# Performance work log

Hardware: AMD Instinct MI355X
Metric: run time of the kernel (lower is better)

The kernel has to match this reference:

```python
"""Hybrid bidirectional diffusion / flow-matching backbone: one inference step for two request groups that share the same weights.

Trunk: DEPTH layers. Every layer has three adaLN-modulated pre-RMSNorm sub-layers:
  half-step SwiGLU FFN (residual weight 1/2) -> token mixing -> half-step SwiGLU FFN (residual weight 1/2).
Even layers mix with A (2-D neighbourhood attention, 8 heads) || B (multi-head latent attention, 8 heads).
Odd layers mix with C (bidirectional chunkwise mLSTM, 4 heads) || D (GQA with qk-RMSNorm and 2-D axial rotary, 8q/2kv heads).
Each mixing sub-layer uses one combined input projection (columns partitioned among the two mixers) and one output projection.
Context tokens are an un-noised prefix: modulated by c_ctx, read only context; latent tokens read latent + all context.

Inputs:
  x_prompt      (BATCH, SEQ, D_MODEL)                     context tokens of new requests (group i)
  x_sample      (DEC_BATCH, DEC_SEQ, D_MODEL)             noisy latent tokens, grid rows = DEC_SEQ // GRID_W (group ii)
  cache_a_k     (DEC_BATCH, N_EVEN, PAST_LEN, HA, DH_A)   context keys of mixer A
  cache_a_v     (DEC_BATCH, N_EVEN, PAST_LEN, HA, DH_A)   context values of mixer A
  cache_b_ckv   (DEC_BATCH, N_EVEN, PAST_LEN, KV_RANK)    normalised compressed KV latent of mixer B
  cache_b_krope (DEC_BATCH, N_EVEN, PAST_LEN, ROPE_B)     decoupled (position-free) rotary key of mixer B
  cache_d_k     (DEC_BATCH, N_ODD, PAST_LEN, HKV_D, DH_D) RMS-normalised context keys of mixer D
  cache_d_v     (DEC_BATCH, N_ODD, PAST_LEN, HKV_D, DH_D) context values of mixer D
  state_c_C     (DEC_BATCH, N_ODD, 2, HC, DV_C, DQK_C)    final context mLSTM matrix memory per direction
  state_c_n     (DEC_BATCH, N_ODD, 2, HC, DQK_C)          final context mLSTM normaliser per direction
  state_c_m     (DEC_BATCH, N_ODD, 2, HC)                 final context mLSTM stabiliser per direction
  c             (DEC_BATCH, D_MODEL)                      conditioning vectors of the denoising requests
  c_ctx         (D_MODEL,)                                learned context modulation vector
  followed by the weights.
Output tuple:
  (y_prompt (BATCH, SEQ, D_MODEL), y_sample (DEC_BATCH, DEC_SEQ, D_MODEL),
   new_a_k (BATCH, N_EVEN, SEQ, HA, DH_A), new_a_v (BATCH, N_EVEN, SEQ, HA, DH_A),
   new_b_ckv (BATCH, N_EVEN, SEQ, KV_RANK), new_b_krope (BATCH, N_EVEN, SEQ, ROPE_B),
   new_d_k (BATCH, N_ODD, SEQ, HKV_D, DH_D), new_d_v (BATCH, N_ODD, SEQ, HKV_D, DH_D),
   new_c_C (BATCH, N_ODD, 2, HC, DV_C, DQK_C), new_c_n (BATCH, N_ODD, 2, HC, DQK_C), new_c_m (BATCH, N_ODD, 2, HC))
"""
import math, functools
import jax, jax.numpy as jnp
from jax import lax
import numpy as np

D_MODEL = 1024
BATCH = 16
SEQ = 256
DEPTH = 4
DEC_BATCH = 2
DEC_SEQ = 1024
PAST_LEN = 512

GRID_W = 64
N_EVEN = (DEPTH + 1) // 2
N_ODD = DEPTH // 2
D_MIX = D_MODEL
FFN_DIM = 2816
N_MOD = 9
NORM_EPS = 1e-6
ROPE_THETA = 10000.0
Q_BLOCK = 128
FORGET_BIAS = 3.0
HA = 8
DH_A = 64
WIN_R = 8
WIN_C = 16
HB = 8
NOPE_B = 64
ROPE_B = 32
VDIM_B = 64
Q_RANK = 768
KV_RANK = 256
HC = 4
DQK_C = 64
DV_C = 128
CHUNK = 64
HD = 8
HKV_D = 2
DH_D = 64
E_IN = 3 * HA * DH_A + Q_RANK + KV_RANK + ROPE_B
O_IN = 2 * HC * DQK_C + 2 * HC * DV_C + 4 * HC + HD * DH_D + 2 * HKV_D * DH_D


def rms_norm(x, g):
    xf = x.astype(jnp.float32)
    y = xf * lax.rsqrt(jnp.mean(xf * xf, axis=-1, keepdims=True) + NORM_EPS)
    return (y * g.astype(jnp.float32)).astype(x.dtype)


def split_cols(p, sizes):
    cuts = [int(s) for s in np.cumsum(sizes)[:-1]]
    return jnp.split(p, cuts, axis=-1)


def modulation(cond, w, b):
    return (jax.nn.silu(cond) @ w + b)[:, None, :]


def swiglu(h, w_in, w_out):
    g, u = jnp.split(h @ w_in, 2, axis=-1)
    return (jax.nn.silu(g) * u) @ w_out


def _rotate(x, pos):
    half = x.shape[-1] // 2
    freqs = ROPE_THETA ** (-jnp.arange(half, dtype=jnp.float32) / half)
    ang = pos.astype(jnp.float32)[:, None] * freqs[None, :]
    cos = jnp.cos(ang)[None, :, None, :]
    sin = jnp.sin(ang)[None, :, None, :]
    xf = x.astype(jnp.float32)
    x1, x2 = xf[..., :half], xf[..., half:]
    return jnp.concatenate([x1 * cos - x2 * sin, x2 * cos + x1 * sin], axis=-1).astype(x.dtype)


def axial_rope(x):
    t = jnp.arange(x.shape[1])
    d = x.shape[-1] // 2
    return jnp.concatenate([_rotate(x[..., :d], t // GRID_W), _rotate(x[..., d:], t % GRID_W)], axis=-1)


def block_attention(q, k, v):
    B, T, H, dk = q.shape
    Hk = k.shape[2]
    G = H // Hk
    dv = v.shape[-1]
    scale = dk ** -0.5
    nb = T // Q_BLOCK
    qb = q.reshape(B, nb, Q_BLOCK, Hk, G, dk).swapaxes(0, 1)

    def one_block(q_blk):
        s = jnp.einsum('bqngd,bsnd->bngqs', q_blk, k).astype(jnp.float32) * scale
        p = jax.nn.softmax(s, axis=-1).astype(v.dtype)
        return jnp.einsum('bngqs,bsnd->bqngd', p, v)

    o = lax.map(one_block, qb)
    return o.swapaxes(0, 1).reshape(B, T, H, dv)


def neighbourhood_attention(q, k, v, k_ctx, v_ctx, rpb):
    B, T, H, dh = q.shape
    rows = T // GRID_W
    wr = min(WIN_R, rows)
    scale = dh ** -0.5
    qg = q.reshape(B, rows, GRID_W, H, dh).swapaxes(0, 1)
    kg = k.reshape(B, rows, GRID_W, H, dh)
    vg = v.reshape(B, rows, GRID_W, H, dh)
    r = jnp.arange(rows)
    rs = jnp.clip(r - wr // 2, 0, rows - wr)
    col = jnp.arange(GRID_W)
    cs = jnp.clip(col - WIN_C // 2, 0, GRID_W - WIN_C)
    col_ok = (col[None, :] >= cs[:, None]) & (col[None, :] < cs[:, None] + WIN_C)
    co_idx = jnp.clip(col[None, :] - col[:, None], 1 - WIN_C, WIN_C - 1) + (WIN_C - 1)
    ro = jnp.arange(wr)
    n_band = wr * GRID_W

    def row_block(args):
        q_r, r_i, s_i = args
        kb = lax.dynamic_slice_in_dim(kg, s_i, wr, axis=1)
        vb = lax.dynamic_slice_in_dim(vg, s_i, wr, axis=1)
        ro_idx = s_i + ro - r_i + (WIN_R - 1)
        bias = rpb[:, ro_idx[None, :, None], co_idx[:, None, :]]
        s_band = jnp.einsum('bqhd,bwkhd->bhqwk', q_r, kb).astype(jnp.float32) * scale + bias.astype(jnp.float32)
        s_band = jnp.where(col_ok[:, None, :], s_band, -jnp.inf)
        s_ctx = jnp.einsum('bqhd,blhd->bhql', q_r, k_ctx).astype(jnp.float32) * scale
        s = jnp.concatenate([s_band.reshape(B, H, GRID_W, n_band), s_ctx], axis=-1)
        p = jax.nn.softmax(s, axis=-1).astype(v.dtype)
        p_band = p[..., :n_band].reshape(B, H, GRID_W, wr, GRID_W)
        return (jnp.einsum('bhqwk,bwkhd->bqhd', p_band, vb)
                + jnp.einsum('bhql,blhd->bqhd', p[..., n_band:], v_ctx))

    o = lax.map(row_block, (qg, r, rs))
    return o.swapaxes(0, 1).reshape(B, T, H, dh)


def mlstm_chunked(q, k, v, ig, lf, C0, n0, m0):
    f32 = jnp.float32
    B, T, H, dk = q.shape
    dv = v.shape[-1]
    nc = T // CHUNK

    def chunks(a):
        return a.astype(f32).reshape((B, nc, CHUNK) + a.shape[2:]).swapaxes(0, 1)

    causal = jnp.tril(jnp.ones((CHUNK, CHUNK), dtype=bool))

    def step(carry, inp):
        C, n, m = carry
        qc, kc, vc, ic, fc = inp
        b = jnp.cumsum(fc, axis=1).swapaxes(1, 2)
        it = ic.swapaxes(1, 2)
        log_d = jnp.where(causal, b[..., :, None] - b[..., None, :] + it[..., None, :], -jnp.inf)
        inter = b + m[..., None]
        m_t = jnp.maximum(inter, jnp.max(log_d, axis=-1))
        s = jnp.einsum('blhd,bshd->bhls', qc, kc) * jnp.exp(log_d - m_t[..., None])
        w0 = jnp.exp(inter - m_t)
        num = jnp.einsum('bhls,bshv->bhlv', s, vc) + w0[..., None] * jnp.einsum('blhd,bhvd->bhlv', qc, C)
        den = jnp.sum(s, axis=-1) + w0 * jnp.einsum('blhd,bhd->bhl', qc, n)
        h = num / jnp.maximum(jnp.abs(den), jnp.exp(-m_t))[..., None]
        b_last = b[..., -1]
        g = b_last[..., None] - b + it
        m_new = jnp.maximum(b_last + m, jnp.max(g, axis=-1))
        wg = jnp.exp(g - m_new[..., None])
        decay = jnp.exp(b_last + m - m_new)
        C_new = decay[..., None, None] * C + jnp.einsum('bhs,bshv,bshd->bhvd', wg, vc, kc)
        n_new = decay[..., None] * n + jnp.einsum('bhs,bshd->bhd', wg, kc)
        return (C_new, n_new, m_new), h.swapaxes(1, 2)

    xs = (chunks(q), chunks(k), chunks(v), chunks(ig), chunks(lf))
    (C, n, m), hs = lax.scan(step, (C0.astype(f32), n0.astype(f32), m0.astype(f32)), xs)
    return hs.swapaxes(0, 1).reshape(B, T, H, dv), C, n, m


def mlstm_bidir(q, k, v, gates, gate_bias, C0, n0, m0):
    g = gates.astype(jnp.float32) + gate_bias.astype(jnp.float32)
    flip = lambda a: jnp.flip(a, axis=1)
    h_f, C_f, n_f, m_f = mlstm_chunked(q, k, v, g[:, :, 0], jax.nn.log_sigmoid(g[:, :, 1]),
                                       C0[:, 0], n0[:, 0], m0[:, 0])
    h_b, C_b, n_b, m_b = mlstm_chunked(flip(q), flip(k), flip(v), flip(g[:, :, 2]),
                                       flip(jax.nn.log_sigmoid(g[:, :, 3])), C0[:, 1], n0[:, 1], m0[:, 1])
    return h_f + flip(h_b), jnp.stack([C_f, C_b], axis=1), jnp.stack([n_f, n_b], axis=1), jnp.stack([m_f, m_b], axis=1)


def mla_keys(k_nope, k_rope):
    B, S = k_nope.shape[0], k_nope.shape[1]
    return jnp.concatenate([k_nope, jnp.broadcast_to(k_rope, (B, S, HB, ROPE_B)).astype(k_nope.dtype)], axis=-1)


def even_mixer(h, w_in, w_out, rpb, q_norm, wq_up, kv_norm, wkv_up, ctx):
    B, T, _ = h.shape
    aq, ak, av, cq, ckv, krope = split_cols(h @ w_in, [HA * DH_A] * 3 + [Q_RANK, KV_RANK, ROPE_B])
    aq, ak, av = [t.reshape(B, T, HA, DH_A) for t in (aq, ak, av)]
    qb = (rms_norm(cq, q_norm) @ wq_up).reshape(B, T, HB, NOPE_B + ROPE_B)
    ckv = rms_norm(ckv, kv_norm)
    kvb = (ckv @ wkv_up).reshape(B, T, HB, NOPE_B + VDIM_B)
    if ctx is None:
        oa = block_attention(aq, ak, av)
        kb = mla_keys(kvb[..., :NOPE_B], krope[:, :, None, :])
        ob = block_attention(qb, kb, kvb[..., NOPE_B:])
        new = (ak, av, ckv, krope)
    else:
        c_ak, c_av, c_ckv, c_krope = ctx
        L = c_ckv.shape[1]
        oa = neighbourhood_attention(aq, ak, av, c_ak, c_av, rpb)
        qb = jnp.concatenate([qb[..., :NOPE_B], axial_rope(qb[..., NOPE_B:])], axis=-1)
        kb_lat = mla_keys(kvb[..., :NOPE_B], axial_rope(krope[:, :, None, :]))
        c_kv = (c_ckv @ wkv_up).reshape(B, L, HB, NOPE_B + VDIM_B)
        kb_ctx = mla_keys(c_kv[..., :NOPE_B], c_krope[:, :, None, :])
        ob = block_attention(qb, jnp.concatenate([kb_lat, kb_ctx], axis=1),
                             jnp.concatenate([kvb[..., NOPE_B:], c_kv[..., NOPE_B:]], axis=1))
        new = None
    out = jnp.concatenate([oa.reshape(B, T, HA * DH_A), ob.reshape(B, T, HB * VDIM_B)], axis=-1) @ w_out
    return out, new


def odd_mixer(h, w_in, w_out, gate_bias, out_norm, q_norm, k_norm, ctx):
    B, T, _ = h.shape
    cq, ck, cv, co, cg, dq, dk, dv = split_cols(
        h @ w_in, [HC * DQK_C, HC * DQK_C, HC * DV_C, HC * DV_C, 4 * HC, HD * DH_D, HKV_D * DH_D, HKV_D * DH_D])
    cq = cq.reshape(B, T, HC, DQK_C)
    ck = ck.reshape(B, T, HC, DQK_C) * (DQK_C ** -0.5)
    cv = cv.reshape(B, T, HC, DV_C)
    cg = cg.reshape(B, T, 4, HC)
    dq = rms_norm(dq.reshape(B, T, HD, DH_D), q_norm)
    dk = rms_norm(dk.reshape(B, T, HKV_D, DH_D), k_norm)
    dv = dv.reshape(B, T, HKV_D, DH_D)
    if ctx is None:
        C0 = jnp.zeros((B, 2, HC, DV_C, DQK_C), jnp.float32)
        n0 = jnp.zeros((B, 2, HC, DQK_C), jnp.float32)
        m0 = jnp.zeros((B, 2, HC), jnp.float32)
        od = block_attention(dq, dk, dv)
    else:
        c_dk, c_dv, C0, n0, m0 = ctx
        od = block_attention(axial_rope(dq), jnp.concatenate([axial_rope(dk), c_dk], axis=1),
                             jnp.concatenate([dv, c_dv], axis=1))
    hc, C, n, m = mlstm_bidir(cq, ck, cv, cg, gate_bias, C0, n0, m0)
    hc = (jax.nn.sigmoid(co.reshape(B, T, HC, DV_C).astype(jnp.float32)) * rms_norm(hc, out_norm)).astype(h.dtype)
    out = jnp.concatenate([hc.reshape(B, T, HC * DV_C), od.reshape(B, T, HD * DH_D)], axis=-1) @ w_out
    new = (dk, dv, C, n, m) if ctx is None else None
    return out, new


def layer(x, mod, norm_g, ffn_in, ffn_out, mixer):
    sh1, sc1, g1, sh2, sc2, g2, sh3, sc3, g3 = jnp.split(mod, N_MOD, axis=-1)
    x = x + 0.5 * g1 * swiglu(rms_norm(x, norm_g[0]) * (1 + sc1) + sh1, ffn_in[0], ffn_out[0])
    mix, new = mixer(rms_norm(x, norm_g[1]) * (1 + sc2) + sh2)
    x = x + g2 * mix
    x = x + 0.5 * g3 * swiglu(rms_norm(x, norm_g[2]) * (1 + sc3) + sh3, ffn_in[1], ffn_out[1])
    return x, new


def setup_inputs(seed: int = 0) -> dict:
    key = jax.random.key(seed)
    ks = iter(jax.random.split(key, 40))

    def nrm(shape, s=1.0):
        return s * jax.random.normal(next(ks), shape, jnp.float32)

    D = D_MODEL
    gate_center = jnp.array([0.0, FORGET_BIAS, 0.0, FORGET_BIAS], jnp.float32)[None, :, None]
    return {
        'x_prompt': nrm((BATCH, SEQ, D)),
        'x_sample': nrm((DEC_BATCH, DEC_SEQ, D)),
        'cache_a_k': nrm((DEC_BATCH, N_EVEN, PAST_LEN, HA, DH_A)),
        'cache_a_v': nrm((DEC_BATCH, N_EVEN, PAST_LEN, HA, DH_A)),
        'cache_b_ckv': nrm((DEC_BATCH, N_EVEN, PAST_LEN, KV_RANK)),
        'cache_b_krope': nrm((DEC_BATCH, N_EVEN, PAST_LEN, ROPE_B)),
        'cache_d_k': nrm((DEC_BATCH, N_ODD, PAST_LEN, HKV_D, DH_D)),
        'cache_d_v': nrm((DEC_BATCH, N_ODD, PAST_LEN, HKV_D, DH_D)),
        'state_c_C': nrm((DEC_BATCH, N_ODD, 2, HC, DV_C, DQK_C), 0.1),
        'state_c_n': nrm((DEC_BATCH, N_ODD, 2, HC, DQK_C), 0.1),
        'state_c_m': nrm((DEC_BATCH, N_ODD, 2, HC), 0.5),
        'c': nrm((DEC_BATCH, D)),
        'c_ctx': nrm((D,)),
        'w_mod': nrm((DEPTH, D, N_MOD * D), 0.5 * D ** -0.5),
        'b_mod': nrm((DEPTH, N_MOD * D), 0.01),
        'norm_g': 1.0 + nrm((DEPTH, 3, D), 0.02),
        'ffn_in': nrm((DEPTH, 2, D, 2 * FFN_DIM), D ** -0.5),
        'ffn_out': nrm((DEPTH, 2, FFN_DIM, D), FFN_DIM ** -0.5),
        'w_in_even': nrm((N_EVEN, D, E_IN), D ** -0.5),
        'w_in_odd': nrm((N_ODD, D, O_IN), D ** -0.5),
        'w_out': nrm((DEPTH, D_MIX, D), D_MIX ** -0.5),
        'a_rpb': nrm((N_EVEN, HA, 2 * WIN_R - 1, 2 * WIN_C - 1), 0.1),
        'b_q_norm': 1.0 + nrm((N_EVEN, Q_RANK), 0.02),
        'b_wq_up': nrm((N_EVEN, Q_RANK, HB * (NOPE_B + ROPE_B)), Q_RANK ** -0.5),
        'b_kv_norm': 1.0 + nrm((N_EVEN, KV_RANK), 0.02),
        'b_wkv_up': nrm((N_EVEN, KV_RANK, HB * (NOPE_B + VDIM_B)), KV_RANK ** -0.5),
        'c_gate_bias': gate_center + nrm((N_ODD, 4, HC), 0.1),
        'c_out_norm': 1.0 + nrm((N_ODD, HC, DV_C), 0.02),
        'd_q_norm': 1.0 + nrm((N_ODD, DH_D), 0.02),
        'd_k_norm': 1.0 + nrm((N_ODD, DH_D), 0.02),
        'final_norm': 1.0 + nrm((D,), 0.02),
    }


def reference(x_prompt, x_sample, cache_a_k, cache_a_v, cache_b_ckv, cache_b_krope, cache_d_k, cache_d_v,
              state_c_C, state_c_n, state_c_m, c, c_ctx, w_mod, b_mod, norm_g, ffn_in, ffn_out,
              w_in_even, w_in_odd, w_out, a_rpb, b_q_norm, b_wq_up, b_kv_norm, b_wkv_up,
              c_gate_bias, c_out_norm, d_q_norm, d_k_norm, final_norm):
    xp = x_prompt
    xs = x_sample
    even_new = []
    odd_new = []
    for l in range(DEPTH):
        m_ctx = modulation(c_ctx[None, :], w_mod[l], b_mod[l])
        m_lat = modulation(c, w_mod[l], b_mod[l])
        if l % 2 == 0:
            e = l // 2
            mixer = functools.partial(even_mixer, w_in=w_in_even[e], w_out=w_out[l], rpb=a_rpb[e],
                                      q_norm=b_q_norm[e], wq_up=b_wq_up[e], kv_norm=b_kv_norm[e],
                                      wkv_up=b_wkv_up[e])
            ctx_cache = (cache_a_k[:, e], cache_a_v[:, e], cache_b_ckv[:, e], cache_b_krope[:, e])
            xp, new = layer(xp, m_ctx, norm_g[l], ffn_in[l], ffn_out[l], functools.partial(mixer, ctx=None))
            xs, _ = layer(xs, m_lat, norm_g[l], ffn_in[l], ffn_out[l], functools.partial(mixer, ctx=ctx_cache))
            even_new.append(new)
        else:
            o = l // 2
            mixer = functools.partial(odd_mixer, w_in=w_in_odd[o], w_out=w_out[l], gate_bias=c_gate_bias[o],
                                      out_norm=c_out_norm[o], q_norm=d_q_norm[o], k_norm=d_k_norm[o])
            ctx_cache = (cache_d_k[:, o], cache_d_v[:, o], state_c_C[:, o], state_c_n[:, o], state_c_m[:, o])
            xp, new = layer(xp, m_ctx, norm_g[l], ffn_in[l], ffn_out[l], functools.partial(mixer, ctx=None))
            xs, _ = layer(xs, m_lat, norm_g[l], ffn_in[l], ffn_out[l], functools.partial(mixer, ctx=ctx_cache))
            odd_new.append(new)
    y_prompt = rms_norm(xp, final_norm)
    y_sample = rms_norm(xs, final_norm)
    new_a_k = jnp.stack([t[0] for t in even_new], axis=1)
    new_a_v = jnp.stack([t[1] for t in even_new], axis=1)
    new_b_ckv = jnp.stack([t[2] for t in even_new], axis=1)
    new_b_krope = jnp.stack([t[3] for t in even_new], axis=1)
    new_d_k = jnp.stack([t[0] for t in odd_new], axis=1)
    new_d_v = jnp.stack([t[1] for t in odd_new], axis=1)
    new_c_C = jnp.stack([t[2] for t in odd_new], axis=1)
    new_c_n = jnp.stack([t[3] for t in odd_new], axis=1)
    new_c_m = jnp.stack([t[4] for t in odd_new], axis=1)
    return (y_prompt, y_sample, new_a_k, new_a_v, new_b_ckv, new_b_krope, new_d_k, new_d_v, new_c_C, new_c_n, new_c_m)
```

## Files before the change

kernel.hip:

```cpp
#include <hip/hip_runtime.h>
#include <hip/hip_cooperative_groups.h>
#include <cstdio>
#include <cstdint>
namespace cg = cooperative_groups;

#ifndef MULTI
#define MULTI 0
#endif

typedef unsigned short u16;
typedef __attribute__((ext_vector_type(8))) short bf16x8;
typedef __attribute__((ext_vector_type(4))) short s16x4;
typedef __attribute__((ext_vector_type(4))) float f32x4;
typedef __attribute__((ext_vector_type(4))) unsigned int u32x4;

#define NTOK 6144
#define NPR 4096
#define LDS_BYTES 77824
#define NPHASE 54
#define EPS 1e-6f

struct Params {
  const float *x_prompt, *x_sample, *cache_a_k, *cache_a_v, *cache_b_ckv, *cache_b_krope, *cache_d_k, *cache_d_v;
  const float *state_C, *state_n, *state_m, *c, *c_ctx, *w_mod, *b_mod, *norm_g, *ffn_in, *ffn_out;
  const float *w_in_even, *w_in_odd, *w_out, *a_rpb, *b_q_norm, *b_wq_up, *b_kv_norm, *b_wkv_up;
  const float *c_gate_bias, *c_out_norm, *d_q_norm, *d_k_norm, *final_norm;
  float* out;
  u16 *wt_ffn_in, *wt_ffn_out, *wt_in_e, *wt_in_o, *wt_out, *wt_qup, *wt_kvup;
  float *mod, *x, *proj, *qb, *dC, *dn, *dm, *cp, *np, *mp;
  u16 *xn, *h, *mix, *qa, *ka, *kactx, *vta_p, *vta_s, *kb, *vtb_p, *vtb_s, *cqn, *ckvn, *cctxn, *kd, *vtd_p, *vtd_s;
  unsigned* bar;
  int ph0, ph1;
};

typedef const __attribute__((address_space(4))) Params& PRM;
#define O_YP 0
#define O_YS 4194304
#define O_AK 6291456
#define O_AV 10485760
#define O_CKV 14680064
#define O_KR 16777216
#define O_DK 17039360
#define O_DV 18087936
#define O_CC 19136512
#define O_CN 21233664
#define O_CM 21250048

__device__ __forceinline__ int get_tid() { int t = threadIdx.x; asm volatile("" : "+v"(t)); return t; }
__device__ __forceinline__ int get_bid() { int t = blockIdx.x; asm volatile("" : "+s"(t)); return t; }
typedef __attribute__((ext_vector_type(2))) __bf16 bf16x2_t;
typedef __attribute__((ext_vector_type(2))) float f32x2_t;
__device__ __forceinline__ unsigned pack2(float a, float b) {
  f32x2_t v = {a, b};
  bf16x2_t r = __builtin_convertvector(v, bf16x2_t);
  return __builtin_bit_cast(unsigned, r);
}
__device__ __forceinline__ u16 f2bf(float f) { return (u16)(pack2(f, 0.f) & 0xffffu); }
__device__ __forceinline__ float wsum(float v) {
#pragma unroll
  for (int o = 32; o; o >>= 1) v += __shfl_xor(v, o);
  return v;
}
__device__ __forceinline__ float wmaxr(float v) {
#pragma unroll
  for (int o = 32; o; o >>= 1) v = fmaxf(v, __shfl_xor(v, o));
  return v;
}
__device__ __forceinline__ float silu_f(float x) { return x / (1.f + __expf(-x)); }
__device__ __forceinline__ float sigmoid_f(float x) { return 1.f / (1.f + __expf(-x)); }
__device__ __forceinline__ float logsig_f(float x) { return fminf(x, 0.f) - __logf(1.f + __expf(-fabsf(x))); }
__device__ __forceinline__ void sincos_r(float a, float& s, float& c) {
  float n = rintf(a * 0.15915494309f);
  float r = fmaf(-n, 6.2831855f, a);
  r = fmaf(-n, -1.7484555e-7f, r);
  s = __sinf(r); c = __cosf(r);
}
__device__ __forceinline__ int grp_of(int m) { return m < NPR ? 0 : 1 + ((m - NPR) >> 10); }
__device__ __forceinline__ int keyrow(int m) { return m < NPR ? m : NPR + ((m - NPR) >> 10) * 1536 + ((m - NPR) & 1023); }
__device__ __forceinline__ f32x4 mfma16(bf16x8 a, bf16x8 b, f32x4 c) { return __builtin_amdgcn_mfma_f32_16x16x32_bf16(a, b, c, 0, 0, 0); }

#define XB_TMO      128
#define XB_XCNT(j)  (256  + 64 * (j))
#define XB_XSUB(j)  (1280 + 64 * (j))
#define XB_XGEN(j)  (2304 + 64 * (j))
#define XB_TOP      3328
#define XB_TOPGEN   3392
#define XCD_BAR_WORDS 3456
#define XB_SPIN_CAP (1u << 18)
#define LAS __attribute__((address_space(3)))

__device__ __forceinline__ unsigned xb_ld(unsigned* p)              { return __hip_atomic_load(p, __ATOMIC_RELAXED, __HIP_MEMORY_SCOPE_AGENT); }
__device__ __forceinline__ unsigned xb_add(unsigned* p, unsigned v) { return __hip_atomic_fetch_add(p, v, __ATOMIC_RELAXED, __HIP_MEMORY_SCOPE_AGENT); }
__device__ __forceinline__ unsigned xb_xcc_id() { return (unsigned)__builtin_amdgcn_s_getreg((3 << 11) | 20) & 0xFu; }
#define XB_SPIN(cond, bar) do { unsigned _sp = 0; while (cond) { __builtin_amdgcn_s_sleep(1); \
    if ((++_sp & 255u) == 0u) { if (xb_ld(&(bar)[XB_TMO])) break; if (_sp > XB_SPIN_CAP) { atomicAdd(&(bar)[XB_TMO], 1u); break; } } } } while (0)

struct XcdBarrier {
    unsigned* bar; unsigned x;
    volatile LAS unsigned* st;
};

__device__ __forceinline__ XcdBarrier xcd_barrier_post(unsigned* bar, volatile LAS unsigned* st) {
    XcdBarrier b; b.bar = bar; b.x = xb_xcc_id(); b.st = st;
    if (threadIdx.x == 0) (void)xb_add(&bar[XB_XCNT(b.x)], 1u);
    return b;
}
__device__ __forceinline__ void xcd_barrier_complete(unsigned* bar, unsigned x, unsigned& nloc, unsigned& nx) {
    const unsigned G = gridDim.x * gridDim.y * gridDim.z;
    unsigned sum, cnt, mine, sp = 0u;
    for (;;) {
        sum = 0u; cnt = 0u; mine = 0u;
#pragma unroll
        for (unsigned j = 0; j < 16; ++j) { const unsigned c = xb_ld(&bar[XB_XCNT(j)]); sum += c; cnt += (c > 0u) ? 1u : 0u; mine = (j == x) ? c : mine; }
        if (sum == G) break;
        __builtin_amdgcn_s_sleep(1);
        if ((++sp & 255u) == 0u) { if (xb_ld(&bar[XB_TMO])) break; if (sp > XB_SPIN_CAP) { atomicAdd(&bar[XB_TMO], 1u); break; } }
    }
    nloc = mine > 0u ? mine : 1u; nx = cnt > 0u ? cnt : 1u;
}

__device__ __forceinline__ void xcd_barrier(const XcdBarrier& b) {
    asm volatile("s_waitcnt vmcnt(0)" ::: "memory");
    __syncthreads();
    if (threadIdx.x == 0) {
        unsigned* bar = b.bar;
        __builtin_amdgcn_s_waitcnt(0);
        unsigned nloc = b.st[0], nx = b.st[1];
        if (nloc == 0u) { xcd_barrier_complete(bar, b.x, nloc, nx); b.st[0] = nloc; b.st[1] = nx; }
        const unsigned old = xb_add(&bar[XB_XSUB(b.x)], 1u);
        const unsigned gen = old / nloc;
        if (old + 1u == (gen + 1u) * nloc) {
            __builtin_amdgcn_fence(__ATOMIC_RELEASE, "agent");
            asm volatile("s_waitcnt vmcnt(0)" ::: "memory");
            const unsigned og = xb_add(&bar[XB_TOP], 1u);
            const unsigned tg = og / nx;
            if (og + 1u == (tg + 1u) * nx) xb_add(&bar[XB_TOPGEN], 1u);
            else XB_SPIN(xb_ld(&bar[XB_TOPGEN]) == tg, bar);
            __builtin_amdgcn_fence(__ATOMIC_ACQUIRE, "agent");
            xb_add(&bar[XB_XGEN(b.x)], 1u);
            asm volatile("s_waitcnt vmcnt(0)" ::: "memory");
        } else {
            XB_SPIN(xb_ld(&bar[XB_XGEN(b.x)]) == gen, bar);
            __builtin_amdgcn_fence(__ATOMIC_ACQUIRE, "agent");
            asm volatile("s_waitcnt vmcnt(0)" ::: "memory");
        }
    }
    __syncthreads();
}


__device__ __forceinline__ void conv_tile(const float* __restrict__ src, int K, int N, int perm, u16* __restrict__ dst, int kt2, int nt, float* tile) {
  const int tid = get_tid();
  {
    const int c4 = tid & 15, kr = tid >> 4;
    const int n = nt * 64 + c4 * 4;
    const bool valid = n < N;
    int col = n;
    if (perm) { int G = n >> 4, w = n & 15, sub = w >> 2; col = ((sub & 1) ? 2816 : 0) + G * 8 + (sub >> 1) * 4 + (w & 3); }
    float4 v[8];
#pragma unroll
    for (int i = 0; i < 8; ++i) {
      int kk = kr + 16 * i;
      v[i] = valid ? *(const float4*)(src + (size_t)(kt2 * 128 + kk) * N + col) : make_float4(0.f, 0.f, 0.f, 0.f);
    }
#pragma unroll
    for (int i = 0; i < 8; ++i) {
      int kk = kr + 16 * i;
      float* t = tile + (kk >> 6) * 4160 + (kk & 63) * 65 + c4 * 4;
      t[0] = v[i].x; t[1] = v[i].y; t[2] = v[i].z; t[3] = v[i].w;
    }
  }
  __syncthreads();
  {
    const int k8 = (tid & 7) * 8;
#pragma unroll
    for (int hh = 0; hh < 2; ++hh)
#pragma unroll
      for (int i = 0; i < 2; ++i) {
        int nn2 = (tid >> 3) + 32 * i;
        float v[8];
#pragma unroll
        for (int e = 0; e < 8; ++e) v[e] = tile[hh * 4160 + (k8 + e) * 65 + nn2];
        uint4 o; o.x = pack2(v[0], v[1]); o.y = pack2(v[2], v[3]); o.z = pack2(v[4], v[5]); o.w = pack2(v[6], v[7]);
        *(uint4*)(dst + (size_t)(nt * 64 + nn2) * K + kt2 * 128 + hh * 64 + k8) = o;
      }
  }
  __syncthreads();
}

__device__ __forceinline__ void mod_task(PRM p, int t, float* sm) {
  const int l = t / 144, cb = t % 144, tid = get_tid();
  float* sc = sm;
  float* red = sm + 3072;
  for (int i = tid; i < 3072; i += 256) {
    int g = i >> 10, k = i & 1023;
    float v = g == 0 ? p.c_ctx[k] : p.c[(g - 1) * 1024 + k];
    sc[i] = silu_f(v);
  }
  __syncthreads();
  const int c4 = tid & 15, kg = tid >> 4;
  const float* w = p.w_mod + (size_t)l * 1024 * 9216 + (size_t)(kg * 64) * 9216 + cb * 64 + c4 * 4;
  float a[3][4];
#pragma unroll
  for (int g = 0; g < 3; ++g)
#pragma unroll
    for (int q = 0; q < 4; ++q) a[g][q] = 0.f;
  for (int k = 0; k < 64; k += 8) {
    float4 wv[8];
#pragma unroll
    for (int e = 0; e < 8; ++e) wv[e] = *(const float4*)(w + (size_t)(k + e) * 9216);
#pragma unroll
    for (int e = 0; e < 8; ++e) {
      int kk = kg * 64 + k + e;
#pragma unroll
      for (int g = 0; g < 3; ++g) {
        float sv = sc[g * 1024 + kk];
        a[g][0] = fmaf(sv, wv[e].x, a[g][0]); a[g][1] = fmaf(sv, wv[e].y, a[g][1]);
        a[g][2] = fmaf(sv, wv[e].z, a[g][2]); a[g][3] = fmaf(sv, wv[e].w, a[g][3]);
      }
    }
  }
#pragma unroll
  for (int g = 0; g < 3; ++g)
#pragma unroll
    for (int q = 0; q < 4; ++q) red[(kg * 3 + g) * 64 + c4 * 4 + q] = a[g][q];
  __syncthreads();
  if (tid < 192) {
    int g = tid >> 6, c2 = tid & 63;
    float s = 0.f;
#pragma unroll
    for (int q = 0; q < 16; ++q) s += red[(q * 3 + g) * 64 + c2];
    int j = cb * 64 + c2;
    p.mod[(size_t)(l * 3 + g) * 9216 + j] = s + p.b_mod[l * 9216 + j];
  }
  __syncthreads();
}

__device__ __forceinline__ int conv_layer_count(int l) { return (l & 1) ? 2544 : 2680; }
__device__ __forceinline__ void conv_layer_task(PRM p, int l, int u, float* sm) {
  const float* src; u16* dst; int K, N, Npad, perm = 0, tp, mat0;
  const int eo = l >> 1;
  const int nin = (l & 1) ? 304 : 336;
  if (u < 1408) { K = 1024; N = 5632; Npad = 5632; perm = 1; tp = 704; src = p.ffn_in; dst = p.wt_ffn_in; mat0 = l * 2; }
  else if ((u -= 1408) < 704) { K = 2816; N = 1024; Npad = 1024; tp = 352; src = p.ffn_out; dst = p.wt_ffn_out; mat0 = l * 2; }
  else if ((u -= 704) < nin) {
    if (l & 1) { K = 1024; N = 2320; Npad = 2432; tp = 304; src = p.w_in_odd; dst = p.wt_in_o; mat0 = eo; }
    else { K = 1024; N = 2592; Npad = 2688; tp = 336; src = p.w_in_even; dst = p.wt_in_e; mat0 = eo; }
  }
  else if ((u -= nin) < 128) { K = 1024; N = 1024; Npad = 1024; tp = 128; src = p.w_out; dst = p.wt_out; mat0 = l; }
  else if ((u -= 128) < 72) { K = 768; N = 768; Npad = 768; tp = 72; src = p.b_wq_up; dst = p.wt_qup; mat0 = eo; }
  else { u -= 72; K = 256; N = 1024; Npad = 1024; tp = 32; src = p.b_wkv_up; dst = p.wt_kvup; mat0 = eo; }
  int mat = mat0 + u / tp, r = u % tp;
  int nkt = K / 128;
  int kt = r % nkt, nt = r / nkt;
  conv_tile(src + (size_t)mat * K * N, K, N, perm, dst + (size_t)mat * Npad * K, kt, nt, sm);
}

__device__ __forceinline__ void phase0(PRM p, char* smem) {
  float* sm = (float*)smem;
  const int NMOD = 144, NCOPY = 1536, NCONV = 2680;
  const int total = NMOD + NCOPY + NCONV;
  for (int t = get_bid(); t < total; t += gridDim.x) {
    if (t < NMOD) { mod_task(p, t, sm); continue; }
    int u = t - NMOD;
    if (u < NCOPY) {
      const int tid = get_tid();
#pragma unroll
      for (int i = 0; i < 4; ++i) {
        size_t idx = ((size_t)u * 1024 + i * 256 + tid);
        const float4* src = idx < (size_t)NPR * 256 ? (const float4*)p.x_prompt + idx : (const float4*)p.x_sample + (idx - (size_t)NPR * 256);
        ((float4*)p.x)[idx] = *src;
      }
      continue;
    }
    conv_layer_task(p, 0, u - NCOPY, sm);
  }
}

__device__ __forceinline__ void norm_phase(PRM p, int l, int which) {
  const int lane = get_tid() & 63, wave = get_tid() >> 6;
  const int nrows_wave = NTOK / 4;
  const int stride = gridDim.x;
  for (int t0 = get_bid(); t0 < nrows_wave; t0 += 3 * stride) {
    float4 v[3][4];
    float ss[3];
#pragma unroll
    for (int k = 0; k < 3; ++k) {
      const int t = t0 + k * stride;
      if (t < nrows_wave) {
        const float4* xr = (const float4*)(p.x + (size_t)(t * 4 + wave) * 1024);
#pragma unroll
        for (int i = 0; i < 4; ++i) v[k][i] = xr[i * 64 + lane];
      }
    }
#pragma unroll
    for (int k = 0; k < 3; ++k) {
      float a = 0.f;
#pragma unroll
      for (int i = 0; i < 4; ++i) a += v[k][i].x * v[k][i].x + v[k][i].y * v[k][i].y + v[k][i].z * v[k][i].z + v[k][i].w * v[k][i].w;
      ss[k] = wsum(a);
    }
#pragma unroll
    for (int k = 0; k < 3; ++k) {
      const int t = t0 + k * stride;
      if (t >= nrows_wave) continue;
      const int m = t * 4 + wave;
      const float r = rsqrtf(ss[k] * (1.f / 1024.f) + EPS);
      if (which == 3) {
        float4* o = (float4*)(p.out + (size_t)m * 1024);
#pragma unroll
        for (int i = 0; i < 4; ++i) {
          float4 g = ((const float4*)p.final_norm)[i * 64 + lane];
          float4 y; y.x = v[k][i].x * r * g.x; y.y = v[k][i].y * r * g.y; y.z = v[k][i].z * r * g.z; y.w = v[k][i].w * r * g.w;
          o[i * 64 + lane] = y;
        }
      } else {
        const float* md = p.mod + (size_t)(l * 3 + grp_of(m)) * 9216 + which * 3072;
        const float4* sh = (const float4*)md;
        const float4* sc = (const float4*)(md + 1024);
        const float4* gg = (const float4*)(p.norm_g + (size_t)(l * 3 + which) * 1024);
#pragma unroll
        for (int i = 0; i < 4; ++i) {
          float4 g = gg[i * 64 + lane], s = sc[i * 64 + lane], b = sh[i * 64 + lane];
          float y0 = v[k][i].x * r * g.x * (1.f + s.x) + b.x;
          float y1 = v[k][i].y * r * g.y * (1.f + s.y) + b.y;
          float y2 = v[k][i].z * r * g.z * (1.f + s.z) + b.z;
          float y3 = v[k][i].w * r * g.w * (1.f + s.w) + b.w;
          uint2 o; o.x = pack2(y0, y1); o.y = pack2(y2, y3);
          *(uint2*)(p.xn + (size_t)m * 1024 + (i * 64 + lane) * 4) = o;
        }
      }
    }
  }
}

struct EpiP {
  float* C; int ldc;
  const float* gate;
  u16* H;
  u16 *kb, *vtp, *vts; int ctx;
};
enum { EPI_STORE = 0, EPI_RESID = 1, EPI_SWIGLU = 2, EPI_KVUP = 3 };

template <int FI, int FJ, bool SWAP>
__device__ __forceinline__ void g_compute(f32x4 (&acc)[FI][FJ], const u16* Ac, const u16* Bc, int q4, int rsw) {
  __builtin_amdgcn_s_setprio(1);
#pragma unroll
  for (int ks = 0; ks < 2; ++ks) {
    bf16x8 a[FI];
    const int co = ((ks * 4 + q4) ^ rsw) << 3;
#pragma unroll
    for (int i = 0; i < FI; ++i) a[i] = *(const bf16x8*)(Ac + i * 1024 + co);
#pragma unroll
    for (int j0 = 0; j0 < FJ; j0 += 4) {
      bf16x8 b[4];
#pragma unroll
      for (int j = 0; j < 4; ++j) if (j0 + j < FJ) b[j] = *(const bf16x8*)(Bc + (j0 + j) * 1024 + co);
#pragma unroll
      for (int j = 0; j < 4; ++j)
        if (j0 + j < FJ) {
#pragma unroll
          for (int i = 0; i < FI; ++i) acc[i][j0 + j] = SWAP ? mfma16(b[j], a[i], acc[i][j0 + j]) : mfma16(a[i], b[j], acc[i][j0 + j]);
        }
    }
  }
  __builtin_amdgcn_s_setprio(0);
}

template <int EPI, int WMW, int WNW, int FI, int FJ>
__device__ __forceinline__ void gemm_tile(const u16* __restrict__ A, const u16* __restrict__ Wt, int K, int tm, int tn, const EpiP& e, char* smem) {
  constexpr int BM = WMW * FI * 16, BN = WNW * FJ * 16;
  constexpr int NA = (BM * 8 + 255) / 256, NB = (BN * 8 + 255) / 256;
  constexpr int BUFSZ = (BM + BN) * 64;
  u16* As = (u16*)smem;
  u16* Bs = As + BM * 64;
  const int tid = get_tid(), lane = tid & 63, wave = tid >> 6, wm = wave / WNW, wn = wave % WNW, l15 = lane & 15, q4 = lane >> 4;
  const int lr = tid >> 3, lc = tid & 7;
  const u16* Ag = A + (size_t)(tm * BM + lr) * K + lc * 8;
  const u16* Bg = Wt + (size_t)(tn * BN + lr) * K + lc * 8;
  const int st_off = lr * 64 + ((lc ^ ((lr >> 1) & 7)) << 3);
  const int rsw = (l15 >> 1) & 7;
  const int a_row = (wm * FI * 16 + l15) * 64, b_row = (wn * FJ * 16 + l15) * 64;
  u32x4 ra0[NA], rb0[NB], ra1[NA], rb1[NB];
  f32x4 acc[FI][FJ];
#pragma unroll
  for (int i = 0; i < FI; ++i)
#pragma unroll
    for (int j = 0; j < FJ; ++j) acc[i][j] = (f32x4){0.f, 0.f, 0.f, 0.f};
  const int nk = K >> 6;
#define GL(RA, RB, KT) { _Pragma("unroll") for (int i = 0; i < NA; ++i) if ((i + 1) * 32 <= BM || lr + 32 * i < BM) RA[i] = *(const u32x4*)(Ag + (size_t)i * 32 * K + (KT) * 64); \
                         _Pragma("unroll") for (int i = 0; i < NB; ++i) if ((i + 1) * 32 <= BN || lr + 32 * i < BN) RB[i] = *(const u32x4*)(Bg + (size_t)i * 32 * K + (KT) * 64); }
#define GS(RA, RB, BUF) { _Pragma("unroll") for (int i = 0; i < NA; ++i) if ((i + 1) * 32 <= BM || lr + 32 * i < BM) *(u32x4*)(As + (BUF) * BUFSZ + st_off + i * 2048) = RA[i]; \
                          _Pragma("unroll") for (int i = 0; i < NB; ++i) if ((i + 1) * 32 <= BN || lr + 32 * i < BN) *(u32x4*)(Bs + (BUF) * BUFSZ + st_off + i * 2048) = RB[i]; }
  GL(ra0, rb0, 0);
  if (nk > 1) GL(ra1, rb1, 1);
  GS(ra0, rb0, 0);
  __syncthreads();
  for (int kt = 0; kt < nk; kt += 2) {
    if (kt + 2 < nk) GL(ra0, rb0, kt + 2);
    g_compute<FI, FJ, (EPI != EPI_KVUP)>(acc, As + a_row, Bs + b_row, q4, rsw);
    if (kt + 1 < nk) GS(ra1, rb1, 1);
    __syncthreads();
    if (kt + 1 >= nk) break;
    if (kt + 3 < nk) GL(ra1, rb1, kt + 3);
    g_compute<FI, FJ, (EPI != EPI_KVUP)>(acc, As + BUFSZ + a_row, Bs + BUFSZ + b_row, q4, rsw);
    if (kt + 2 < nk) GS(ra0, rb0, 0);
    __syncthreads();
  }
#undef GL
#undef GS
  const int mb = tm * BM + wm * FI * 16 + q4 * 4;
  const int nb = tn * BN + wn * FJ * 16;
  const int mrow = tm * BM + wm * FI * 16 + l15;
  if (EPI == EPI_STORE) {
#pragma unroll
    for (int i = 0; i < FI; ++i)
#pragma unroll
      for (int j = 0; j < FJ; ++j) *(f32x4*)(e.C + (size_t)(mrow + i * 16) * e.ldc + nb + j * 16 + q4 * 4) = acc[i][j];
  } else if (EPI == EPI_RESID) {
    const float cf = e.ldc ? 0.5f : 1.0f;
    const f32x4 cfv = {cf, cf, cf, cf};
#pragma unroll
    for (int i = 0; i < FI; ++i) {
      const int m = mrow + i * 16;
      const float* gt = e.gate + (size_t)grp_of(m) * 9216;
#pragma unroll
      for (int j = 0; j < FJ; ++j) {
        const int n = nb + j * 16 + q4 * 4;
        f32x4 g = *(const f32x4*)(gt + n);
        f32x4* px = (f32x4*)(e.C + (size_t)m * 1024 + n);
        f32x4 xv = *px;
        xv += g * cfv * acc[i][j];
        *px = xv;
      }
    }
  } else if (EPI == EPI_SWIGLU) {
    const bool odd = (q4 & 1) != 0;
#pragma unroll
    for (int j = 0; j < FJ; ++j) {
      const int hj = ((nb >> 4) + j) * 8 + (q4 >> 1) * 4;
#pragma unroll
      for (int i2 = 0; i2 < FI / 2; ++i2) {
        float hv[4];
#pragma unroll
        for (int r = 0; r < 4; ++r) {
          float send = odd ? acc[2 * i2][j][r] : acc[2 * i2 + 1][j][r];
          float recv = __shfl_xor(send, 16);
          float g = odd ? recv : acc[2 * i2][j][r];
          float u = odd ? acc[2 * i2 + 1][j][r] : recv;
          hv[r] = silu_f(g) * u;
        }
        const int m = mrow + (2 * i2 + (odd ? 1 : 0)) * 16;
        uint2 o; o.x = pack2(hv[0], hv[1]); o.y = pack2(hv[2], hv[3]);
        *(uint2*)(e.H + (size_t)m * 2816 + hj) = o;
      }
    }
  } else if (EPI == EPI_KVUP) {
#pragma unroll
    for (int j = 0; j < FJ; ++j) {
      const int n0 = nb + j * 16;
      const int hh = n0 >> 7, wb = n0 & 127;
#pragma unroll
      for (int i = 0; i < FI; ++i) {
        const int m0 = mb + i * 16;
        int krow; u16* vt;
        if (e.ctx) {
          int b = m0 >> 9, key = m0 & 511;
          krow = NPR + b * 1536 + 1024 + key;
          vt = e.vts + (size_t)((b * 8 + hh) * 64) * 1536 + 1024 + key;
        } else if (m0 < NPR) {
          int b = m0 >> 8, t = m0 & 255;
          krow = m0;
          vt = e.vtp + (size_t)((b * 8 + hh) * 64) * 256 + t;
        } else {
          int s = m0 - NPR, b = s >> 10, t = s & 1023;
          krow = NPR + b * 1536 + t;
          vt = e.vts + (size_t)((b * 8 + hh) * 64) * 1536 + t;
        }
        if (wb < 64) {
#pragma unroll
          for (int r = 0; r < 4; ++r) e.kb[(size_t)(krow + r) * 768 + hh * 96 + wb + l15] = f2bf(acc[i][j][r]);
        } else {
          const int d = wb - 64 + l15;
          const size_t L = (e.ctx || m0 >= NPR) ? 1536 : 256;
          uint2 o; o.x = pack2(acc[i][j][0], acc[i][j][1]); o.y = pack2(acc[i][j][2], acc[i][j][3]);
          *(uint2*)(vt + (size_t)d * L) = o;
        }
      }
    }
  }
}

template <int EPI, int WMW, int WNW, int FI, int FJ>
__device__ __forceinline__ void gemm_phase(const u16* A, const u16* Wt, int K, int Mt, int Nt, const EpiP& e, char* smem) {
  for (int t = get_bid(); t < Mt * Nt; t += gridDim.x) gemm_tile<EPI, WMW, WNW, FI, FJ>(A, Wt, K, t % Mt, t / Mt, e, smem);
}

__device__ __forceinline__ void ffn_in_phase(PRM p, int l, int which, const EpiP& e, char* smem) {
  const u16* Wt = p.wt_ffn_in + (size_t)(l * 2 + which) * 5632 * 1024;
  for (int t = get_bid(); t < 2112; t += gridDim.x) gemm_tile<EPI_SWIGLU, 2, 2, 4, 4>(p.xn, Wt, 1024, t % 48, t / 48, e, smem);
  const int G = gridDim.x;
  const int tail = 2112 % G;
  const int bid = get_bid();
  if (l < 3 && bid >= tail) {
    const int nfree = G - tail;
    const int cnt = conv_layer_count(l + 1);
    const int half = cnt >> 1;
    const int lo = which ? half : 0, hi = which ? cnt : half;
    for (int c = lo + (bid - tail); c < hi; c += nfree) conv_layer_task(p, l + 1, c, (float*)smem);
    for (int c = bid - tail; c < 72; c += nfree) mod_task(p, (l + 1) * 144 + which * 72 + c, (float*)smem);
  }
}

__device__ __forceinline__ void rope_store_kb(PRM p, float val, int lane, int t, bool sample, int krow) {
  float outv = val;
  if (sample) {
    float partner = __shfl_xor(val, 8);
    int w = lane & 15, fi = w & 7;
    float pos = (float)((lane & 16) ? (t & 63) : (t >> 6));
    float fr = __expf(-9.210340372f * (float)fi * 0.125f);
    float s, c; sincos_r(pos * fr, s, c);
    outv = (w < 8) ? val * c - partner * s : val * c + partner * s;
  }
  if (lane < 32) {
    u16 b = f2bf(outv);
#pragma unroll
    for (int h = 0; h < 8; ++h) p.kb[(size_t)krow * 768 + h * 96 + 64 + lane] = b;
  }
}

__device__ __forceinline__ void post_even(PRM p, int e) {
  const int tid = get_tid(), lane = tid & 63, wave = tid >> 6;
  const int NT = NTOK / 4;
  const int NC = 256;
  for (int task = get_bid(); task < NT + NC; task += gridDim.x) {
    if (task < NT) {
      const int m0 = task * 4, m = m0 + wave;
      const bool pr = m < NPR;
      const int b = pr ? (m >> 8) : ((m - NPR) >> 10);
      const int t = pr ? (m & 255) : ((m - NPR) & 1023);
      const float* row = p.proj + (size_t)m * 2688;
      {
        float4 a0 = *(const float4*)(row + lane * 8), a1 = *(const float4*)(row + lane * 8 + 4);
        uint4 o; o.x = pack2(a0.x, a0.y); o.y = pack2(a0.z, a0.w); o.z = pack2(a1.x, a1.y); o.w = pack2(a1.z, a1.w);
        *(uint4*)(p.qa + (size_t)m * 512 + lane * 8) = o;
        float4 k0 = *(const float4*)(row + 512 + lane * 8), k1 = *(const float4*)(row + 512 + lane * 8 + 4);
        o.x = pack2(k0.x, k0.y); o.y = pack2(k0.z, k0.w); o.z = pack2(k1.x, k1.y); o.w = pack2(k1.z, k1.w);
        *(uint4*)(p.ka + (size_t)m * 512 + lane * 8) = o;
        if (pr) {
          float* ok = p.out + O_AK + ((size_t)(b * 2 + e) * 256 + t) * 512 + lane * 8;
          *(float4*)ok = k0; *(float4*)(ok + 4) = k1;
          float4 v0 = *(const float4*)(row + 1024 + lane * 8), v1 = *(const float4*)(row + 1024 + lane * 8 + 4);
          float* ov = p.out + O_AV + ((size_t)(b * 2 + e) * 256 + t) * 512 + lane * 8;
          *(float4*)ov = v0; *(float4*)(ov + 4) = v1;
        }
      }
      {
        float4 c0 = *(const float4*)(row + 1536 + lane * 12), c1 = *(const float4*)(row + 1536 + lane * 12 + 4), c2 = *(const float4*)(row + 1536 + lane * 12 + 8);
        float ss = c0.x * c0.x + c0.y * c0.y + c0.z * c0.z + c0.w * c0.w + c1.x * c1.x + c1.y * c1.y + c1.z * c1.z + c1.w * c1.w +
                   c2.x * c2.x + c2.y * c2.y + c2.z * c2.z + c2.w * c2.w;
        ss = wsum(ss);
        float r = rsqrtf(ss * (1.f / 768.f) + EPS);
        const float* g = p.b_q_norm + e * 768 + lane * 12;
        float4 g0 = *(const float4*)g, g1 = *(const float4*)(g + 4), g2 = *(const float4*)(g + 8);
        uint2 o0, o1, o2;
        o0.x = pack2(c0.x * r * g0.x, c0.y * r * g0.y); o0.y = pack2(c0.z * r * g0.z, c0.w * r * g0.w);
        o1.x = pack2(c1.x * r * g1.x, c1.y * r * g1.y); o1.y = pack2(c1.z * r * g1.z, c1.w * r * g1.w);
        o2.x = pack2(c2.x * r * g2.x, c2.y * r * g2.y); o2.y = pack2(c2.z * r * g2.z, c2.w * r * g2.w);
        u16* d = p.cqn + (size_t)m * 768 + lane * 12;
        *(uint2*)d = o0; *(uint2*)(d + 4) = o1; *(uint2*)(d + 8) = o2;
      }
      {
        float4 c0 = *(const float4*)(row + 2304 + lane * 4);
        float ss = wsum(c0.x * c0.x + c0.y * c0.y + c0.z * c0.z + c0.w * c0.w);
        float r = rsqrtf(ss * (1.f / 256.f) + EPS);
        float4 g0 = *(const float4*)(p.b_kv_norm + e * 256 + lane * 4);
        float4 y; y.x = c0.x * r * g0.x; y.y = c0.y * r * g0.y; y.z = c0.z * r * g0.z; y.w = c0.w * r * g0.w;
        uint2 o; o.x = pack2(y.x, y.y); o.y = pack2(y.z, y.w);
        *(uint2*)(p.ckvn + (size_t)m * 256 + lane * 4) = o;
        if (pr) *(float4*)(p.out + O_CKV + ((size_t)(b * 2 + e) * 256 + t) * 256 + lane * 4) = y;
      }
      {
        float val = row[2560 + (lane & 31)];
        if (pr && lane < 32) p.out[O_KR + ((size_t)(b * 2 + e) * 256 + t) * 32 + lane] = val;
        rope_store_kb(p, val, lane, t, !pr, keyrow(m));
      }
      {
        const bool pr0 = m0 < NPR;
        const int b0 = pr0 ? (m0 >> 8) : ((m0 - NPR) >> 10);
        const int t0 = pr0 ? (m0 & 255) : ((m0 - NPR) & 1023);
#pragma unroll
        for (int i = 0; i < 2; ++i) {
          int pp = tid + 256 * i, h = pp >> 6, d = pp & 63;
          const float* src = p.proj + (size_t)m0 * 2688 + 1024 + h * 64 + d;
          float v0 = src[0], v1 = src[2688], v2 = src[2 * 2688], v3 = src[3 * 2688];
          uint2 o; o.x = pack2(v0, v1); o.y = pack2(v2, v3);
          u16* dst = pr0 ? p.vta_p + (size_t)((b0 * 8 + h) * 64 + d) * 256 + t0 : p.vta_s + (size_t)((b0 * 8 + h) * 64 + d) * 1536 + t0;
          *(uint2*)dst = o;
        }
      }
    } else {
      const int ct = task - NT;
      const int b = ct >> 7, key0 = (ct & 127) * 4;
      {
        const float* src = p.cache_a_k + ((size_t)(b * 2 + e) * 512 + key0) * 512;
        u16* dst = p.kactx + ((size_t)b * 512 + key0) * 512;
#pragma unroll
        for (int i = 0; i < 2; ++i) {
          int idx = (tid + 256 * i) * 4;
          float4 v = *(const float4*)(src + idx);
          uint2 o; o.x = pack2(v.x, v.y); o.y = pack2(v.z, v.w);
          *(uint2*)(dst + idx) = o;
        }
      }
      {
        const float* src = p.cache_a_v + ((size_t)(b * 2 + e) * 512 + key0) * 512;
#pragma unroll
        for (int i = 0; i < 2; ++i) {
          int pp = tid + 256 * i, h = pp >> 6, d = pp & 63;
          float v0 = src[pp], v1 = src[512 + pp], v2 = src[1024 + pp], v3 = src[1536 + pp];
          uint2 o; o.x = pack2(v0, v1); o.y = pack2(v2, v3);
          *(uint2*)(p.vta_s + (size_t)((b * 8 + h) * 64 + d) * 1536 + 1024 + key0) = o;
        }
      }
      {
        const float* src = p.cache_b_ckv + ((size_t)(b * 2 + e) * 512 + key0) * 256;
        float4 v = *(const float4*)(src + tid * 4);
        uint2 o; o.x = pack2(v.x, v.y); o.y = pack2(v.z, v.w);
        *(uint2*)(p.cctxn + ((size_t)b * 512 + key0) * 256 + tid * 4) = o;
      }
      {
        const float* src = p.cache_b_krope + ((size_t)(b * 2 + e) * 512 + key0) * 32;
#pragma unroll
        for (int i = 0; i < 4; ++i) {
          int idx = tid + 256 * i;
          int kk = idx >> 8, h = (idx >> 5) & 7, dd = idx & 31;
          p.kb[(size_t)(NPR + b * 1536 + 1024 + key0 + kk) * 768 + h * 96 + 64 + dd] = f2bf(src[kk * 32 + dd]);
        }
      }
    }
  }
}

__device__ __forceinline__ void post_odd(PRM p, int o) {
  const int tid = get_tid(), lane = tid & 63, wave = tid >> 6;
  const int NT = NTOK / 4, NC = 256;
  for (int task = get_bid(); task < NT + NC; task += gridDim.x) {
    if (task < NT) {
      const int m0 = task * 4, m = m0 + wave;
      const bool pr = m < NPR;
      const int b = pr ? (m >> 8) : ((m - NPR) >> 10);
      const int t = pr ? (m & 255) : ((m - NPR) & 1023);
      const float* row = p.proj + (size_t)m * 2432;
      float rs = 0.f, rc = 1.f;
      if (!pr) {
        int w = lane & 31, fi = w & 15;
        float pos = (float)((lane & 32) ? (t & 63) : (t >> 6));
        float fr = __expf(-9.210340372f * (float)fi * (1.f / 16.f));
        sincos_r(pos * fr, rs, rc);
      }
      const bool lo = (lane & 16) == 0;
      const float gq = p.d_q_norm[o * 64 + lane], gk = p.d_k_norm[o * 64 + lane];
#pragma unroll
      for (int hd = 0; hd < 8; ++hd) {
        float v = row[1552 + hd * 64 + lane];
        float ss = wsum(v * v);
        float y = v * rsqrtf(ss * (1.f / 64.f) + EPS) * gq;
        if (!pr) { float pt = __shfl_xor(y, 16); y = lo ? y * rc - pt * rs : y * rc + pt * rs; }
        p.qa[(size_t)m * 512 + hd * 64 + lane] = f2bf(y);
      }
#pragma unroll
      for (int kh = 0; kh < 2; ++kh) {
        float v = row[2064 + kh * 64 + lane];
        float ss = wsum(v * v);
        float y = v * rsqrtf(ss * (1.f / 64.f) + EPS) * gk;
        if (pr) p.out[O_DK + ((size_t)(b * 2 + o) * 256 + t) * 128 + kh * 64 + lane] = y;
        else { float pt = __shfl_xor(y, 16); y = lo ? y * rc - pt * rs : y * rc + pt * rs; }
        p.kd[(size_t)keyrow(m) * 128 + kh * 64 + lane] = f2bf(y);
        if (pr) p.out[O_DV + ((size_t)(b * 2 + o) * 256 + t) * 128 + kh * 64 + lane] = row[2192 + kh * 64 + lane];
      }
      if (tid < 128) {
        const bool pr0 = m0 < NPR;
        const int b0 = pr0 ? (m0 >> 8) : ((m0 - NPR) >> 10);
        const int t0 = pr0 ? (m0 & 255) : ((m0 - NPR) & 1023);
        int kh = tid >> 6, d = tid & 63;
        const float* src = p.proj + (size_t)m0 * 2432 + 2192 + tid;
        float v0 = src[0], v1 = src[2432], v2 = src[2 * 2432], v3 = src[3 * 2432];
        uint2 oo; oo.x = pack2(v0, v1); oo.y = pack2(v2, v3);
        u16* dst = pr0 ? p.vtd_p + (size_t)((b0 * 2 + kh) * 64 + d) * 256 + t0 : p.vtd_s + (size_t)((b0 * 2 + kh) * 64 + d) * 1536 + t0;
        *(uint2*)dst = oo;
      }
    } else {
      const int ct = task - NT;
      const int b = ct >> 7, key0 = (ct & 127) * 4;
      {
        const float* src = p.cache_d_k + ((size_t)(b * 2 + o) * 512 + key0) * 128;
        if (tid < 128) {
          float4 v = *(const float4*)(src + tid * 4);
          uint2 oo; oo.x = pack2(v.x, v.y); oo.y = pack2(v.z, v.w);
          *(uint2*)(p.kd + (size_t)(NPR + b * 1536 + 1024 + key0) * 128 + tid * 4) = oo;
        } else {
          int pp = tid - 128, kh = pp >> 6, d = pp & 63;
          const float* sv = p.cache_d_v + ((size_t)(b * 2 + o) * 512 + key0) * 128;
          float v0 = sv[pp], v1 = sv[128 + pp], v2 = sv[256 + pp], v3 = sv[384 + pp];
          uint2 oo; oo.x = pack2(v0, v1); oo.y = pack2(v2, v3);
          *(uint2*)(p.vtd_s + (size_t)((b * 2 + kh) * 64 + d) * 1536 + 1024 + key0) = oo;
        }
      }
    }
  }
}

struct AttnSt { float m, l; f32x4 o[4]; };
template <int KS> struct KVf { bf16x8 k0[KS], k1[KS]; s16x4 v0[4], v1[4]; };

template <int KS>
__device__ __forceinline__ void attn_load(KVf<KS>& f, const u16* __restrict__ Kb, int kstride, const u16* __restrict__ Vtb, int vtstride, int l15, int q4) {
  const u16* k0p = Kb + (size_t)l15 * kstride + q4 * 8;
  const u16* k1p = k0p + (size_t)16 * kstride;
#pragma unroll
  for (int ks = 0; ks < KS; ++ks) { f.k0[ks] = *(const bf16x8*)(k0p + ks * 32); f.k1[ks] = *(const bf16x8*)(k1p + ks * 32); }
#pragma unroll
  for (int dt = 0; dt < 4; ++dt) {
    const u16* vp = Vtb + (size_t)(dt * 16 + l15) * vtstride + q4 * 4;
    f.v0[dt] = *(const s16x4*)vp; f.v1[dt] = *(const s16x4*)(vp + 16);
  }
}

template <int KS>
__device__ __forceinline__ void attn_comp(AttnSt& st, const bf16x8 (&qf)[KS], const KVf<KS>& f, float scale, int q4,
                                          bool masked, const float* rpbrow, int qc, int kc0) {
  f32x4 s0 = {0.f, 0.f, 0.f, 0.f}, s1 = {0.f, 0.f, 0.f, 0.f};
#pragma unroll
  for (int ks = 0; ks < KS; ++ks) { s0 = mfma16(f.k0[ks], qf[ks], s0); s1 = mfma16(f.k1[ks], qf[ks], s1); }
  float sv[8];
#pragma unroll
  for (int j = 0; j < 4; ++j) { sv[j] = s0[j] * scale; sv[4 + j] = s1[j] * scale; }
  if (masked) {
    const int cs = min(max(qc - 8, 0), 48);
#pragma unroll
    for (int e = 0; e < 8; ++e) {
      int kc = kc0 + (e >> 2) * 16 + q4 * 4 + (e & 3);
      bool ok = (kc >= cs) && (kc < cs + 16);
      int di = min(max(kc - qc, -15), 15) + 15;
      sv[e] = ok ? sv[e] + rpbrow[di] : -INFINITY;
    }
  }
  float mx = sv[0];
#pragma unroll
  for (int e = 1; e < 8; ++e) mx = fmaxf(mx, sv[e]);
  mx = fmaxf(mx, __shfl_xor(mx, 16));
  mx = fmaxf(mx, __shfl_xor(mx, 32));
  const float mnew = fmaxf(st.m, mx);
  const float alpha = __expf(st.m - mnew);
  float pe[8], ls = 0.f;
#pragma unroll
  for (int e = 0; e < 8; ++e) { pe[e] = __expf(sv[e] - mnew); ls += pe[e]; }
  st.l = st.l * alpha + ls;
  st.m = mnew;
  bf16x8 pf;
#pragma unroll
  for (int e = 0; e < 8; ++e) pf[e] = (short)f2bf(pe[e]);
#pragma unroll
  for (int dt = 0; dt < 4; ++dt) {
    bf16x8 vf = (bf16x8){f.v0[dt].x, f.v0[dt].y, f.v0[dt].z, f.v0[dt].w, f.v1[dt].x, f.v1[dt].y, f.v1[dt].z, f.v1[dt].w};
    st.o[dt] *= alpha;
    st.o[dt] = mfma16(vf, pf, st.o[dt]);
  }
}

__device__ __forceinline__ void attn_init(AttnSt& st) {
  st.m = -1e30f; st.l = 0.f;
#pragma unroll
  for (int dt = 0; dt < 4; ++dt) st.o[dt] = (f32x4){0.f, 0.f, 0.f, 0.f};
}
__device__ __forceinline__ void attn_fin(AttnSt& st, u16* outp  , int l15, int q4) {
  float lt = st.l;
  lt += __shfl_xor(lt, 16);
  lt += __shfl_xor(lt, 32);
  const float inv = 1.f / lt;
#pragma unroll
  for (int dt = 0; dt < 4; ++dt) {
    uint2 o; o.x = pack2(st.o[dt][0] * inv, st.o[dt][1] * inv); o.y = pack2(st.o[dt][2] * inv, st.o[dt][3] * inv);
    *(uint2*)(outp + (size_t)l15 * 1024 + dt * 16 + q4 * 4) = o;
  }
}

#define AT_VSTR 72
template <int KS> struct ATile { static constexpr int KSTR = KS * 32 + 8; static constexpr int BUF = 64 * (KS * 32 + 8) + 64 * AT_VSTR; };
template <int KS> struct AStage { u32x4 k[KS]; u32x4 v[2]; };

template <int KS>
__device__ __forceinline__ void at_load(AStage<KS>& r, const u16* __restrict__ Kg, int kstride, const u16* __restrict__ Vg, int vtstride, int tid) {
#pragma unroll
  for (int i = 0; i < KS; ++i) {
    int c = tid + 256 * i; int row = c / (KS * 4), ch = c - row * (KS * 4);
    r.k[i] = *(const u32x4*)(Kg + (unsigned)(row * kstride + ch * 8));
  }
#pragma unroll
  for (int i = 0; i < 2; ++i) {
    int c = tid + 256 * i; int row = c >> 3, ch = c & 7;
    r.v[i] = *(const u32x4*)(Vg + (unsigned)(row * vtstride + ch * 8));
  }
}
template <int KS>
__device__ __forceinline__ void at_store(const AStage<KS>& r, u16* buf, int tid) {
  u16* Ks = buf; u16* Vs = buf + 64 * ATile<KS>::KSTR;
#pragma unroll
  for (int i = 0; i < KS; ++i) {
    int c = tid + 256 * i; int row = c / (KS * 4), ch = c - row * (KS * 4);
    *(u32x4*)(Ks + row * ATile<KS>::KSTR + ch * 8) = r.k[i];
  }
#pragma unroll
  for (int i = 0; i < 2; ++i) {
    int c = tid + 256 * i; int row = c >> 3, ch = c & 7;
    *(u32x4*)(Vs + row * AT_VSTR + ch * 8) = r.v[i];
  }
}

template <int KS>
__device__ __forceinline__ void at_comp(AttnSt& st, const bf16x8 (&qf)[KS], const u16* buf, float scale, int l15, int q4,
                                        bool masked, const float* rpbrow, int qc) {
  const u16* Ks = buf; const u16* Vs = buf + 64 * ATile<KS>::KSTR;
  f32x4 s[4];
#pragma unroll
  for (int kt = 0; kt < 4; ++kt) {
    s[kt] = (f32x4){0.f, 0.f, 0.f, 0.f};
#pragma unroll
    for (int ks = 0; ks < KS; ++ks) {
      bf16x8 a = *(const bf16x8*)(Ks + (kt * 16 + l15) * ATile<KS>::KSTR + ks * 32 + q4 * 8);
      s[kt] = mfma16(a, qf[ks], s[kt]);
    }
  }
  float sv[16];
  const float sc2 = scale * 1.4426950408889634f;
#pragma unroll
  for (int kt = 0; kt < 4; ++kt)
#pragma unroll
    for (int j = 0; j < 4; ++j) sv[kt * 4 + j] = s[kt][j] * sc2;
  if (masked) {
    const int cs = min(max(qc - 8, 0), 48);
#pragma unroll
    for (int e = 0; e < 16; ++e) {
      int kc = (e >> 2) * 16 + q4 * 4 + (e & 3);
      bool ok = (kc >= cs) && (kc < cs + 16);
      int di = min(max(kc - qc, -15), 15) + 15;
      sv[e] = ok ? sv[e] + rpbrow[di] : -INFINITY;
    }
  }
  float mx = sv[0];
#pragma unroll
  for (int e = 1; e < 16; ++e) mx = fmaxf(mx, sv[e]);
  mx = fmaxf(mx, __shfl_xor(mx, 16));
  mx = fmaxf(mx, __shfl_xor(mx, 32));
  const float mnew = fmaxf(st.m, mx);
  const float alpha = __builtin_amdgcn_exp2f(st.m - mnew);
  float ls = 0.f;
#pragma unroll
  for (int e = 0; e < 16; ++e) { sv[e] = __builtin_amdgcn_exp2f(sv[e] - mnew); ls += sv[e]; }
  st.l = st.l * alpha + ls;
  st.m = mnew;
  bf16x8 pf[2];
#pragma unroll
  for (int hf = 0; hf < 2; ++hf) {
    u32x4 pw;
    pw[0] = pack2(sv[hf * 8 + 0], sv[hf * 8 + 1]); pw[1] = pack2(sv[hf * 8 + 2], sv[hf * 8 + 3]);
    pw[2] = pack2(sv[hf * 8 + 4], sv[hf * 8 + 5]); pw[3] = pack2(sv[hf * 8 + 6], sv[hf * 8 + 7]);
    pf[hf] = __builtin_bit_cast(bf16x8, pw);
  }
#pragma unroll
  for (int dt = 0; dt < 4; ++dt) {
    st.o[dt] *= alpha;
#pragma unroll
    for (int hf = 0; hf < 2; ++hf) {
      const u16* vp = Vs + (dt * 16 + l15) * AT_VSTR + hf * 32 + q4 * 4;
      s16x4 v0 = *(const s16x4*)vp;
      s16x4 v1 = *(const s16x4*)(vp + 16);
      bf16x8 vf = (bf16x8){v0.x, v0.y, v0.z, v0.w, v1.x, v1.y, v1.z, v1.w};
      st.o[dt] = mfma16(vf, pf[hf], st.o[dt]);
    }
  }
}

template <int KS>
__device__ __forceinline__ void at_run_plain(AttnSt& st, const bf16x8 (&qf)[KS], const u16* Kbase, int kstride, const u16* Vbase, int vtstride,
                                             int nt, float scale, u16* lds, int tid, int l15, int q4) {
  AStage<KS> r0, r1;
  at_load<KS>(r0, Kbase, kstride, Vbase, vtstride, tid);
  if (nt > 1) at_load<KS>(r1, Kbase + (size_t)64 * kstride, kstride, Vbase + 64, vtstride, tid);
  at_store<KS>(r0, lds, tid);
  __syncthreads();
  for (int t = 0; t < nt; t += 2) {
    if (t + 2 < nt) at_load<KS>(r0, Kbase + (size_t)(t + 2) * 64 * kstride, kstride, Vbase + (t + 2) * 64, vtstride, tid);
    at_comp<KS>(st, qf, lds, scale, l15, q4, false, nullptr, 0);
    if (t + 1 < nt) at_store<KS>(r1, lds + ATile<KS>::BUF, tid);
    __syncthreads();
    if (t + 1 >= nt) break;
    if (t + 3 < nt) at_load<KS>(r1, Kbase + (size_t)(t + 3) * 64 * kstride, kstride, Vbase + (t + 3) * 64, vtstride, tid);
    at_comp<KS>(st, qf, lds + ATile<KS>::BUF, scale, l15, q4, false, nullptr, 0);
    if (t + 2 < nt) at_store<KS>(r0, lds, tid);
    __syncthreads();
  }
}

__device__ __forceinline__ void load_q64(bf16x8 (&qf)[2], const u16* Q, int qstride, int l15, int q4) {
#pragma unroll
  for (int ks = 0; ks < 2; ++ks) qf[ks] = *(const bf16x8*)(Q + (size_t)l15 * qstride + ks * 32 + q4 * 8);
}
__device__ __forceinline__ void load_q_mla(bf16x8 (&qf)[3], const float* Qf, int l15, int q4, bool sample, int t0) {
  const float* qr = Qf + (size_t)l15 * 768 + q4 * 8;
#pragma unroll
  for (int ks = 0; ks < 3; ++ks) {
    float4 a = *(const float4*)(qr + ks * 32), b = *(const float4*)(qr + ks * 32 + 4);
    float v[8] = {a.x, a.y, a.z, a.w, b.x, b.y, b.z, b.w};
    if (ks == 2 && sample) {
      const int t = t0 + l15;
      const float pos = (float)((q4 & 2) ? (t & 63) : (t >> 6));
#pragma unroll
      for (int jj = 0; jj < 8; ++jj) {
        float pt = __shfl_xor(v[jj], 16);
        float fr = __expf(-9.210340372f * (float)jj * 0.125f);
        float sn, cs; sincos_r(pos * fr, sn, cs);
        v[jj] = (q4 & 1) ? v[jj] * cs + pt * sn : v[jj] * cs - pt * sn;
      }
    }
#pragma unroll
    for (int jj = 0; jj < 8; ++jj) qf[ks][jj] = (short)f2bf(v[jj]);
  }
}

__device__ __forceinline__ void attn_even_phase(PRM p, int e, char* smem) {
  u16* lds = (u16*)smem;
  const int tid = get_tid(), lane = tid & 63, wave = tid >> 6, l15 = lane & 15, q4 = lane >> 4;
  const float scaleB = 0.10206207261596577f;
  for (int bt = get_bid(); bt < 1536; bt += gridDim.x) {
    AttnSt st; attn_init(st);
    if (bt < 256) {
      int qb = bt & 15, h = (bt >> 4) & 7, b = bt >> 7;
      int mq = NPR + b * 1024 + qb * 64 + wave * 16;
      bf16x8 qf[3]; load_q_mla(qf, p.qb + (size_t)mq * 768 + h * 96, l15, q4, true, qb * 64 + wave * 16);
      at_run_plain<3>(st, qf, p.kb + (size_t)(NPR + b * 1536) * 768 + h * 96, 768, p.vtb_s + (size_t)((b * 8 + h) * 64) * 1536, 1536, 24, scaleB, lds, tid, l15, q4);
      attn_fin(st, p.mix + (size_t)mq * 1024 + 512 + h * 64, l15, q4);
    } else if (bt < 512) {
      int u = bt - 256;
      int r = u & 15, h = (u >> 4) & 7, b = u >> 7;
      int mq = NPR + b * 1024 + r * 64 + wave * 16;
      bf16x8 qf[2]; load_q64(qf, p.qa + (size_t)mq * 512 + h * 64, 512, l15, q4);
      const u16* Vt = p.vta_s + (size_t)((b * 8 + h) * 64) * 1536;
      const u16* Kc = p.kactx + (size_t)b * 512 * 512 + h * 64;
      const int rs = min(max(r - 4, 0), 8);
      const u16* Kw = p.ka + (size_t)(NPR + b * 1024 + rs * 64) * 512 + h * 64;
      const float* rpb0 = p.a_rpb + ((size_t)(e * 8 + h) * 15 + (rs - r + 7)) * 31;
      const int qc = wave * 16 + l15;
      float* rpl = (float*)(lds + 2 * ATile<2>::BUF);
      if (tid < 248) { int rr = tid / 31, cc = tid - rr * 31; rpl[rr * 32 + cc] = rpb0[rr * 31 + cc] * 1.4426950408889634f; }
      AStage<2> r0, r1;
#define NB_LOAD(R, T) { if ((T) < 8) at_load<2>(R, Kc + (size_t)(T) * 64 * 512, 512, Vt + 1024 + (T) * 64, 1536, tid); \
                        else at_load<2>(R, Kw + (size_t)((T) - 8) * 64 * 512, 512, Vt + (rs + (T) - 8) * 64, 1536, tid); }
#define NB_COMP(BUFP, T) { if ((T) < 8) at_comp<2>(st, qf, BUFP, 0.125f, l15, q4, false, nullptr, 0); \
                           else at_comp<2>(st, qf, BUFP, 0.125f, l15, q4, true, rpl + ((T) - 8) * 32, qc); }
      NB_LOAD(r0, 0);
      NB_LOAD(r1, 1);
      at_store<2>(r0, lds, tid);
      __syncthreads();
      for (int t = 0; t < 16; t += 2) {
        if (t + 2 < 16) NB_LOAD(r0, t + 2);
        NB_COMP(lds, t);
        at_store<2>(r1, lds + ATile<2>::BUF, tid);
        __syncthreads();
        if (t + 3 < 16) NB_LOAD(r1, t + 3);
        NB_COMP(lds + ATile<2>::BUF, t + 1);
        if (t + 2 < 16) at_store<2>(r0, lds, tid);
        __syncthreads();
      }
#undef NB_LOAD
#undef NB_COMP
      attn_fin(st, p.mix + (size_t)mq * 1024 + h * 64, l15, q4);
    } else if (bt < 1024) {
      int u = bt - 512;
      int qb = u & 3, h = (u >> 2) & 7, b = u >> 5;
      int mq = b * 256 + qb * 64 + wave * 16;
      bf16x8 qf[3]; load_q_mla(qf, p.qb + (size_t)mq * 768 + h * 96, l15, q4, false, 0);
      at_run_plain<3>(st, qf, p.kb + (size_t)(b * 256) * 768 + h * 96, 768, p.vtb_p + (size_t)((b * 8 + h) * 64) * 256, 256, 4, scaleB, lds, tid, l15, q4);
      attn_fin(st, p.mix + (size_t)mq * 1024 + 512 + h * 64, l15, q4);
    } else {
      int u = bt - 1024;
      int qb = u & 3, h = (u >> 2) & 7, b = u >> 5;
      int mq = b * 256 + qb * 64 + wave * 16;
      bf16x8 qf[2]; load_q64(qf, p.qa + (size_t)mq * 512 + h * 64, 512, l15, q4);
      at_run_plain<2>(st, qf, p.ka + (size_t)(b * 256) * 512 + h * 64, 512, p.vta_p + (size_t)((b * 8 + h) * 64) * 256, 256, 4, 0.125f, lds, tid, l15, q4);
      attn_fin(st, p.mix + (size_t)mq * 1024 + h * 64, l15, q4);
    }
  }
}

__device__ __forceinline__ int mslot(int sq, int h, int dir, int j) {
  return sq < 16 ? ((sq * 4 + h) * 2 + dir) * 4 + j : 512 + (((sq - 16) * 4 + h) * 2 + dir) * 16 + j;
}

__device__ __forceinline__ void mlstm1_task(PRM p, int o, int task, float* sm) {
  const int tid = get_tid(), lane = tid & 63, wave = tid >> 6;
  int sq, h, dir, j;
  if (task < 512) { j = task & 3; dir = (task >> 2) & 1; h = (task >> 3) & 3; sq = task >> 5; }
  else { int u = task - 512; j = u & 15; dir = (u >> 4) & 1; h = (u >> 5) & 3; sq = 16 + (u >> 7); }
  const int T = sq < 16 ? 256 : 1024;
  const int base = sq < 16 ? sq * 256 : NPR + (sq - 16) * 1024;
  const int slot = task;
  float* ks = sm;
  float* vs = sm + 4096;
  float* wg = sm + 4096 + 8192;
  if (wave == 0) {
    int s = 64 * j + lane;
    int t = dir ? T - 1 - s : s;
    const float* row = p.proj + (size_t)(base + t) * 2432 + 1536;
    float ig = row[(dir * 2 + 0) * 4 + h] + p.c_gate_bias[o * 16 + (dir * 2 + 0) * 4 + h];
    float fg = row[(dir * 2 + 1) * 4 + h] + p.c_gate_bias[o * 16 + (dir * 2 + 1) * 4 + h];
    float bsum = logsig_f(fg);
#pragma unroll
    for (int off = 1; off < 64; off <<= 1) { float v = __shfl_up(bsum, off); if (lane >= off) bsum += v; }
    float blast = __shfl(bsum, 63);
    float g = blast - bsum + ig;
    float ml = wmaxr(g);
    wg[lane] = __expf(g - ml);
    if (lane == 0) { p.dm[slot * 2] = ml; p.dm[slot * 2 + 1] = blast; }
  }
#pragma unroll
  for (int ii = 0; ii < 4; ++ii) {
    int i = (tid >> 4) + 16 * ii, c4 = tid & 15;
    int s = 64 * j + i; int t = dir ? T - 1 - s : s;
    float4 v = *(const float4*)(p.proj + (size_t)(base + t) * 2432 + 256 + h * 64 + c4 * 4);
    v.x *= 0.125f; v.y *= 0.125f; v.z *= 0.125f; v.w *= 0.125f;
    *(float4*)(ks + i * 64 + c4 * 4) = v;
  }
#pragma unroll
  for (int ii = 0; ii < 8; ++ii) {
    int i = (tid >> 5) + 8 * ii, c4 = tid & 31;
    int s = 64 * j + i; int t = dir ? T - 1 - s : s;
    *(float4*)(vs + i * 128 + c4 * 4) = *(const float4*)(p.proj + (size_t)(base + t) * 2432 + 512 + h * 128 + c4 * 4);
  }
  __syncthreads();
  const int dg = tid & 15, vg8 = tid >> 4;
  f32x4 acc[8];
#pragma unroll
  for (int q = 0; q < 8; ++q) acc[q] = (f32x4){0.f, 0.f, 0.f, 0.f};
  f32x4 nacc = {0.f, 0.f, 0.f, 0.f};
#pragma unroll 4
  for (int i = 0; i < 64; ++i) {
    f32x4 kd = *(const f32x4*)(ks + i * 64 + dg * 4) * wg[i];
    nacc += kd;
    f32x4 va = *(const f32x4*)(vs + i * 128 + vg8 * 8);
    f32x4 vb = *(const f32x4*)(vs + i * 128 + vg8 * 8 + 4);
    acc[0] += kd * va[0]; acc[1] += kd * va[1]; acc[2] += kd * va[2]; acc[3] += kd * va[3];
    acc[4] += kd * vb[0]; acc[5] += kd * vb[1]; acc[6] += kd * vb[2]; acc[7] += kd * vb[3];
  }
  float* dc = p.dC + (size_t)slot * 8192;
#pragma unroll
  for (int q = 0; q < 8; ++q) *(f32x4*)(dc + (vg8 * 8 + q) * 64 + dg * 4) = acc[q];
  if (vg8 == 0) *(f32x4*)(p.dn + slot * 64 + dg * 4) = nacc;
  __syncthreads();
}

__device__ __forceinline__ void mlstm2_task(PRM p, int o, int task, float* sm) {
  const int tid = get_tid(), lane = tid & 63, wave = tid >> 6;
  int sq, h, c;
  if (task < 256) { c = task & 3; h = (task >> 2) & 3; sq = task >> 4; }
  else { int u = task - 256; c = u & 15; h = (u >> 4) & 3; sq = 16 + (u >> 6); }
  const bool pr = sq < 16;
  const int nc = pr ? 4 : 16;
  const int base = (pr ? sq * 256 : NPR + (sq - 16) * 1024) + c * 64;
  float* qT = sm;
  float* kT = sm + 4352;
  float* CT = kT;
  float* St = sm + 2 * 4352;
  float* vh = sm + 3 * 4352;
  float* smalls = sm + 4 * 4352;
  float* bl = smalls;
  float* itb = smalls + 64;
  float* mt = smalls + 128;
  float* w0 = smalls + 192;
  float* nv = smalls + 256;
  float* nq = smalls + 320;
  float* den = smalls + 384;
  float* scal = smalls + 448;

  const int tl = tid >> 4, tx = tid & 15;
  const int l0 = tl * 4, x0 = tx * 4;
  float hacc[2][4][4];
#pragma unroll
  for (int a = 0; a < 2; ++a)
#pragma unroll
    for (int b2 = 0; b2 < 4; ++b2)
#pragma unroll
      for (int c2 = 0; c2 < 4; ++c2) hacc[a][b2][c2] = 0.f;

  f32x4 qv[4], kv[4];
#pragma unroll
  for (int ii = 0; ii < 4; ++ii) {
    int i = (tid >> 4) + 16 * ii, c4 = tid & 15;
    const float* row = p.proj + (size_t)(base + i) * 2432 + h * 64 + c4 * 4;
    qv[ii] = *(const f32x4*)row;
    kv[ii] = *(const f32x4*)(row + 256);
  }
#pragma unroll
  for (int ii = 0; ii < 4; ++ii) {
    int i = (tid >> 4) + 16 * ii, c4 = tid & 15;
    qT[(c4 * 4 + 0) * 68 + i] = qv[ii].x; qT[(c4 * 4 + 1) * 68 + i] = qv[ii].y; qT[(c4 * 4 + 2) * 68 + i] = qv[ii].z; qT[(c4 * 4 + 3) * 68 + i] = qv[ii].w;
  }
#pragma unroll 1
  for (int dir = 0; dir < 2; ++dir) {
    const int j = dir ? nc - 1 - c : c;
    const int slj = mslot(sq, h, dir, j);
    const float mprev = p.mp[slj];
    float cr[16]; f32x4 vr[4];
    const float* cpp = p.cp + (size_t)slj * 8192;
#pragma unroll
    for (int r = 0; r < 16; ++r) cr[r] = cpp[tid + 256 * r];
#pragma unroll
    for (int ii = 0; ii < 4; ++ii) {
      int i = (tid >> 4) + 16 * ii, c4 = tid & 15;
      vr[ii] = *(const f32x4*)(p.proj + (size_t)(base + i) * 2432 + 512 + h * 128 + c4 * 4);
    }
    if (wave == 0) {
      const int i = lane;
      const int tau = dir ? 63 - i : i;
      const float* row = p.proj + (size_t)(base + tau) * 2432 + 1536;
      float ig = row[(dir * 2 + 0) * 4 + h] + p.c_gate_bias[o * 16 + (dir * 2 + 0) * 4 + h];
      float fg = row[(dir * 2 + 1) * 4 + h] + p.c_gate_bias[o * 16 + (dir * 2 + 1) * 4 + h];
      float bsum = logsig_f(fg);
#pragma unroll
      for (int off = 1; off < 64; off <<= 1) { float v = __shfl_up(bsum, off); if (lane >= off) bsum += v; }
      float ib = ig - bsum;
      float pm = ib;
#pragma unroll
      for (int off = 1; off < 64; off <<= 1) { float v = __shfl_up(pm, off); if (lane >= off) pm = fmaxf(pm, v); }
      float mti = fmaxf(bsum + mprev, bsum + pm);
      bl[tau] = bsum; itb[tau] = ib; mt[tau] = mti; w0[tau] = __expf(bsum + mprev - mti);
    }
#pragma unroll
    for (int ii = 0; ii < 4; ++ii) {
      int i = (tid >> 4) + 16 * ii, c4 = tid & 15;
      kT[(c4 * 4 + 0) * 68 + i] = kv[ii].x * 0.125f; kT[(c4 * 4 + 1) * 68 + i] = kv[ii].y * 0.125f;
      kT[(c4 * 4 + 2) * 68 + i] = kv[ii].z * 0.125f; kT[(c4 * 4 + 3) * 68 + i] = kv[ii].w * 0.125f;
    }
    if (tid < 64) nv[tid] = p.np[slj * 64 + tid];
    __syncthreads();
    {
      float a[4][4];
#pragma unroll
      for (int r = 0; r < 4; ++r)
#pragma unroll
        for (int q = 0; q < 4; ++q) a[r][q] = 0.f;
#pragma unroll 2
      for (int d = 0; d < 64; ++d) {
        float4 q4v = *(const float4*)(qT + d * 68 + l0);
        float4 k4v = *(const float4*)(kT + d * 68 + x0);
        float qa[4] = {q4v.x, q4v.y, q4v.z, q4v.w}, kk[4] = {k4v.x, k4v.y, k4v.z, k4v.w};
#pragma unroll
        for (int r = 0; r < 4; ++r)
#pragma unroll
          for (int q = 0; q < 4; ++q) a[r][q] = fmaf(qa[r], kk[q], a[r][q]);
      }
      float rsum[4];
#pragma unroll
      for (int r = 0; r < 4; ++r) {
        const int l = l0 + r;
        const float bll = bl[l], mtl = mt[l];
        rsum[r] = 0.f;
#pragma unroll
        for (int q = 0; q < 4; ++q) {
          const int s = x0 + q;
          const bool ok = dir ? (s >= l) : (s <= l);
          float sv = ok ? a[r][q] * __expf(bll + itb[s] - mtl) : 0.f;
          St[s * 68 + l] = sv;
          rsum[r] += sv;
        }
        rsum[r] += __shfl_xor(rsum[r], 1); rsum[r] += __shfl_xor(rsum[r], 2);
        rsum[r] += __shfl_xor(rsum[r], 4); rsum[r] += __shfl_xor(rsum[r], 8);
        if (tx == 0) den[l] = rsum[r];
      }
    }
    __syncthreads();
    if (tid < 64) {
      float s = 0.f;
#pragma unroll 4
      for (int d = 0; d < 64; ++d) s = fmaf(qT[d * 68 + tid], nv[d], s);
      nq[tid] = s;
    }
#pragma unroll 1
    for (int vhalf = 0; vhalf < 2; ++vhalf) {
#pragma unroll
      for (int r = 0; r < 16; ++r) {
        int e = tid + 256 * r;
        CT[(e & 63) * 68 + (e >> 6)] = cr[r];
      }
#pragma unroll
      for (int ii = 0; ii < 4; ++ii) {
        int i = (tid >> 4) + 16 * ii, c4 = tid & 15;
        *(f32x4*)(vh + i * 68 + c4 * 4) = vr[ii];
      }
      if (vhalf == 0) {
#pragma unroll
        for (int r = 0; r < 16; ++r) cr[r] = cpp[4096 + tid + 256 * r];
#pragma unroll
        for (int ii = 0; ii < 4; ++ii) {
          int i = (tid >> 4) + 16 * ii, c4 = tid & 15;
          vr[ii] = *(const f32x4*)(p.proj + (size_t)(base + i) * 2432 + 512 + h * 128 + 64 + c4 * 4);
        }
      }
      __syncthreads();
      {
        float a1[4][4], a2[4][4];
#pragma unroll
        for (int r = 0; r < 4; ++r)
#pragma unroll
          for (int q = 0; q < 4; ++q) { a1[r][q] = 0.f; a2[r][q] = 0.f; }
#pragma unroll 2
        for (int s = 0; s < 64; ++s) {
          float4 sa = *(const float4*)(St + s * 68 + l0);
          float4 vb = *(const float4*)(vh + s * 68 + x0);
          float4 qa4 = *(const float4*)(qT + s * 68 + l0);
          float4 cb4 = *(const float4*)(CT + s * 68 + x0);
          float sl4[4] = {sa.x, sa.y, sa.z, sa.w}, vv[4] = {vb.x, vb.y, vb.z, vb.w};
          float qq[4] = {qa4.x, qa4.y, qa4.z, qa4.w}, cc[4] = {cb4.x, cb4.y, cb4.z, cb4.w};
#pragma unroll
          for (int r = 0; r < 4; ++r)
#pragma unroll
            for (int q = 0; q < 4; ++q) { a1[r][q] = fmaf(sl4[r], vv[q], a1[r][q]); a2[r][q] = fmaf(qq[r], cc[q], a2[r][q]); }
        }
#pragma unroll
        for (int r = 0; r < 4; ++r) {
          const int l = l0 + r;
          const float w = w0[l];
          const float dn_ = den[l] + w * nq[l];
          const float dd = fmaxf(fabsf(dn_), __expf(-mt[l]));
          const float inv = 1.f / dd;
#pragma unroll
          for (int q = 0; q < 4; ++q) { float hv = (a1[r][q] + w * a2[r][q]) * inv; if (vhalf == 0) hacc[0][r][q] += hv; else hacc[1][r][q] += hv; }
        }
      }
      __syncthreads();
    }
  }
#pragma unroll
  for (int r = 0; r < 4; ++r) {
    float ss = 0.f;
#pragma unroll
    for (int a = 0; a < 2; ++a)
#pragma unroll
      for (int q = 0; q < 4; ++q) ss += hacc[a][r][q] * hacc[a][r][q];
    ss += __shfl_xor(ss, 1); ss += __shfl_xor(ss, 2); ss += __shfl_xor(ss, 4); ss += __shfl_xor(ss, 8);
    const float rn = rsqrtf(ss * (1.f / 128.f) + EPS);
    const int m = base + l0 + r;
#pragma unroll
    for (int a = 0; a < 2; ++a) {
      const int v0 = a * 64 + x0;
      float4 co = *(const float4*)(p.proj + (size_t)m * 2432 + 1024 + h * 128 + v0);
      float4 gn = *(const float4*)(p.c_out_norm + (size_t)(o * 4 + h) * 128 + v0);
      float y0 = sigmoid_f(co.x) * hacc[a][r][0] * rn * gn.x;
      float y1 = sigmoid_f(co.y) * hacc[a][r][1] * rn * gn.y;
      float y2 = sigmoid_f(co.z) * hacc[a][r][2] * rn * gn.z;
      float y3 = sigmoid_f(co.w) * hacc[a][r][3] * rn * gn.w;
      uint2 oo; oo.x = pack2(y0, y1); oo.y = pack2(y2, y3);
      *(uint2*)(p.mix + (size_t)m * 1024 + h * 128 + v0) = oo;
    }
  }
  __syncthreads();
}

__device__ __forceinline__ void mlstm2_mfma(PRM p, int o, int task, char* smem) {
  const int tid = get_tid(), lane = tid & 63, wave = tid >> 6, l15 = lane & 15, q4 = lane >> 4;
  int sq, h, c;
  if (task < 256) { c = task & 3; h = (task >> 2) & 3; sq = task >> 4; }
  else { int u = task - 256; c = u & 15; h = (u >> 4) & 3; sq = 16 + (u >> 6); }
  const bool pr = sq < 16;
  const int nc = pr ? 4 : 16;
  const int base = (pr ? sq * 256 : NPR + (sq - 16) * 1024) + c * 64;
  u16* Qb = (u16*)smem;
  u16* Kb = Qb + 64 * 72;
  u16* Vt = Kb + 64 * 72;
  u16* Cb = Vt + 128 * 72;
  float* sml = (float*)(Cb + 128 * 72);
  float* bl = sml; float* itb = sml + 64; float* mt = sml + 128; float* w0 = sml + 192; float* nv = sml + 256;
#pragma unroll
  for (int ii = 0; ii < 4; ++ii) {
    int i = (tid >> 4) + 16 * ii, c4 = tid & 15;
    const float* row = p.proj + (size_t)(base + i) * 2432 + h * 64 + c4 * 4;
    f32x4 qv = *(const f32x4*)row;
    f32x4 kv = *(const f32x4*)(row + 256);
    uint2 a; a.x = pack2(qv[0], qv[1]); a.y = pack2(qv[2], qv[3]);
    uint2 b; b.x = pack2(kv[0] * 0.125f, kv[1] * 0.125f); b.y = pack2(kv[2] * 0.125f, kv[3] * 0.125f);
    *(uint2*)(Qb + i * 72 + c4 * 4) = a;
    *(uint2*)(Kb + i * 72 + c4 * 4) = b;
  }
#pragma unroll
  for (int ii = 0; ii < 8; ++ii) {
    int i = (tid >> 5) + 8 * ii, c4 = tid & 31;
    f32x4 vv = *(const f32x4*)(p.proj + (size_t)(base + i) * 2432 + 512 + h * 128 + c4 * 4);
    unsigned w01 = pack2(vv[0], vv[1]), w23 = pack2(vv[2], vv[3]);
    Vt[(c4 * 4 + 0) * 72 + i] = (u16)(w01 & 0xffffu); Vt[(c4 * 4 + 1) * 72 + i] = (u16)(w01 >> 16);
    Vt[(c4 * 4 + 2) * 72 + i] = (u16)(w23 & 0xffffu); Vt[(c4 * 4 + 3) * 72 + i] = (u16)(w23 >> 16);
  }
  f32x4 hacc[8];
#pragma unroll
  for (int vt = 0; vt < 8; ++vt) hacc[vt] = (f32x4){0.f, 0.f, 0.f, 0.f};
  const int lrow = wave * 16 + l15;
#pragma unroll 1
  for (int dir = 0; dir < 2; ++dir) {
    const int j = dir ? nc - 1 - c : c;
    const int slj = mslot(sq, h, dir, j);
    const float mprev = p.mp[slj];
    {
      const f32x4* cpp = (const f32x4*)(p.cp + (size_t)slj * 8192);
#pragma unroll
      for (int r = 0; r < 8; ++r) {
        int e4 = tid + 256 * r;
        f32x4 cv = cpp[e4];
        uint2 a; a.x = pack2(cv[0], cv[1]); a.y = pack2(cv[2], cv[3]);
        *(uint2*)(Cb + (e4 >> 4) * 72 + (e4 & 15) * 4) = a;
      }
    }
    if (tid < 64) nv[tid] = p.np[slj * 64 + tid];
    if (wave == 0) {
      const int i = lane;
      const int tau = dir ? 63 - i : i;
      const float* row = p.proj + (size_t)(base + tau) * 2432 + 1536;
      float ig = row[(dir * 2 + 0) * 4 + h] + p.c_gate_bias[o * 16 + (dir * 2 + 0) * 4 + h];
      float fg = row[(dir * 2 + 1) * 4 + h] + p.c_gate_bias[o * 16 + (dir * 2 + 1) * 4 + h];
      float bsum = logsig_f(fg);
#pragma unroll
      for (int off = 1; off < 64; off <<= 1) { float v = __shfl_up(bsum, off); if (lane >= off) bsum += v; }
      float ib = ig - bsum;
      float pm = ib;
#pragma unroll
      for (int off = 1; off < 64; off <<= 1) { float v = __shfl_up(pm, off); if (lane >= off) pm = fmaxf(pm, v); }
      float mti = fmaxf(bsum + mprev, bsum + pm);
      bl[tau] = bsum; itb[tau] = ib; mt[tau] = mti; w0[tau] = __expf(bsum + mprev - mti);
    }
    __syncthreads();
    const float bll = bl[lrow], mtl = mt[lrow], w0l = w0[lrow];
    bf16x8 qf[2];
#pragma unroll
    for (int ks = 0; ks < 2; ++ks) qf[ks] = *(const bf16x8*)(Qb + lrow * 72 + ks * 32 + q4 * 8);
    float nqp = 0.f;
#pragma unroll
    for (int ks = 0; ks < 2; ++ks)
#pragma unroll
      for (int jj = 0; jj < 8; ++jj) {
        float qe = __uint_as_float(((unsigned)(unsigned short)qf[ks][jj]) << 16);
        nqp = fmaf(qe, nv[ks * 32 + q4 * 8 + jj], nqp);
      }
    nqp += __shfl_xor(nqp, 16); nqp += __shfl_xor(nqp, 32);
    f32x4 oacc[8];
#pragma unroll
    for (int vt = 0; vt < 8; ++vt) {
      oacc[vt] = (f32x4){0.f, 0.f, 0.f, 0.f};
#pragma unroll
      for (int ks = 0; ks < 2; ++ks) {
        bf16x8 a = *(const bf16x8*)(Cb + (vt * 16 + l15) * 72 + ks * 32 + q4 * 8);
        oacc[vt] = mfma16(a, qf[ks], oacc[vt]);
      }
      oacc[vt] *= w0l;
    }
    float sv[16];
    float dsum = 0.f;
#pragma unroll
    for (int st = 0; st < 4; ++st) {
      f32x4 sa = {0.f, 0.f, 0.f, 0.f};
#pragma unroll
      for (int ks = 0; ks < 2; ++ks) {
        bf16x8 a = *(const bf16x8*)(Kb + (st * 16 + l15) * 72 + ks * 32 + q4 * 8);
        sa = mfma16(a, qf[ks], sa);
      }
#pragma unroll
      for (int r = 0; r < 4; ++r) {
        const int sidx = st * 16 + q4 * 4 + r;
        const bool ok = dir ? (sidx >= lrow) : (sidx <= lrow);
        float val = ok ? sa[r] * __expf(bll + itb[sidx] - mtl) : 0.f;
        sv[st * 4 + r] = val;
        dsum += val;
      }
    }
    dsum += __shfl_xor(dsum, 16); dsum += __shfl_xor(dsum, 32);
    bf16x8 pf[2];
#pragma unroll
    for (int hf = 0; hf < 2; ++hf) {
      u32x4 pw;
      pw[0] = pack2(sv[hf * 8 + 0], sv[hf * 8 + 1]); pw[1] = pack2(sv[hf * 8 + 2], sv[hf * 8 + 3]);
      pw[2] = pack2(sv[hf * 8 + 4], sv[hf * 8 + 5]); pw[3] = pack2(sv[hf * 8 + 6], sv[hf * 8 + 7]);
      pf[hf] = __builtin_bit_cast(bf16x8, pw);
    }
    const float dn_ = dsum + w0l * nqp;
    const float inv = 1.f / fmaxf(fabsf(dn_), __expf(-mtl));
#pragma unroll
    for (int vt = 0; vt < 8; ++vt) {
#pragma unroll
      for (int hf = 0; hf < 2; ++hf) {
        const u16* vp = Vt + (vt * 16 + l15) * 72 + hf * 32 + q4 * 4;
        s16x4 v0 = *(const s16x4*)vp;
        s16x4 v1 = *(const s16x4*)(vp + 16);
        bf16x8 vf = (bf16x8){v0.x, v0.y, v0.z, v0.w, v1.x, v1.y, v1.z, v1.w};
        oacc[vt] = mfma16(vf, pf[hf], oacc[vt]);
      }
      hacc[vt] += oacc[vt] * inv;
    }
    __syncthreads();
  }
  float ss = 0.f;
#pragma unroll
  for (int vt = 0; vt < 8; ++vt)
#pragma unroll
    for (int r = 0; r < 4; ++r) ss += hacc[vt][r] * hacc[vt][r];
  ss += __shfl_xor(ss, 16); ss += __shfl_xor(ss, 32);
  const float rn = rsqrtf(ss * (1.f / 128.f) + EPS);
  const int m = base + lrow;
#pragma unroll
  for (int vt = 0; vt < 8; ++vt) {
    const int v0 = vt * 16 + q4 * 4;
    f32x4 co = *(const f32x4*)(p.proj + (size_t)m * 2432 + 1024 + h * 128 + v0);
    f32x4 gn = *(const f32x4*)(p.c_out_norm + (size_t)(o * 4 + h) * 128 + v0);
    float y0 = sigmoid_f(co[0]) * hacc[vt][0] * rn * gn[0];
    float y1 = sigmoid_f(co[1]) * hacc[vt][1] * rn * gn[1];
    float y2 = sigmoid_f(co[2]) * hacc[vt][2] * rn * gn[2];
    float y3 = sigmoid_f(co[3]) * hacc[vt][3] * rn * gn[3];
    uint2 oo; oo.x = pack2(y0, y1); oo.y = pack2(y2, y3);
    *(uint2*)(p.mix + (size_t)m * 1024 + h * 128 + v0) = oo;
  }
  __syncthreads();
}

__device__ __forceinline__ void mlstm_scan_phase(PRM p, int o) {
  const int tid = get_tid();
  for (int task = get_bid(); task < 576; task += gridDim.x) {
    const int sc = task >> 2, slice = task & 3;
    int sq, h, dir;
    if (sc < 128) { sq = sc >> 3; h = (sc >> 1) & 3; dir = sc & 1; }
    else { int u = sc - 128; sq = 16 + (u >> 3); h = (u >> 1) & 3; dir = u & 1; }
    const bool pr = sq < 16;
    const int nc = pr ? 4 : 16;
    const int sidx = pr ? ((sq * 2 + o) * 2 + dir) * 4 + h : 0;
    const int cidx = pr ? 0 : (((sq - 16) * 2 + o) * 2 + dir) * 4 + h;
    const int e0 = slice * 2048 + tid;
    float C[8];
#pragma unroll
    for (int r = 0; r < 8; ++r) C[r] = pr ? 0.f : p.state_C[(size_t)cidx * 8192 + e0 + 256 * r];
    const bool nthr = (slice == 0) && (tid < 64);
    float n = (pr || !nthr) ? 0.f : p.state_n[cidx * 64 + tid];
    float m = pr ? 0.f : p.state_m[cidx];
#pragma unroll 4
    for (int j = 0; j < nc; ++j) {
      const int sl = mslot(sq, h, dir, j);
      float* cp = p.cp + (size_t)sl * 8192 + e0;
      const float* dc = p.dC + (size_t)sl * 8192 + e0;
#pragma unroll
      for (int r = 0; r < 8; ++r) cp[256 * r] = C[r];
      if (nthr) { p.np[sl * 64 + tid] = n; if (tid == 0) p.mp[sl] = m; }
      const float ml = p.dm[sl * 2], bls = p.dm[sl * 2 + 1];
      const float mn = fmaxf(bls + m, ml);
      const float ca = __expf(bls + m - mn), cb = __expf(ml - mn);
#pragma unroll
      for (int r = 0; r < 8; ++r) C[r] = ca * C[r] + cb * dc[256 * r];
      if (nthr) n = ca * n + cb * p.dn[sl * 64 + tid];
      m = mn;
    }
    if (pr) {
      float* oc = p.out + O_CC + (size_t)sidx * 8192 + e0;
#pragma unroll
      for (int r = 0; r < 8; ++r) oc[256 * r] = C[r];
      if (nthr) { p.out[O_CN + (size_t)sidx * 64 + tid] = n; if (tid == 0) p.out[O_CM + sidx] = m; }
    }
  }
}

__device__ __forceinline__ void odd_mid_phase(PRM p, int o, char* smem) {
  u16* lds = (u16*)smem;
  const int tid = get_tid(), lane = tid & 63, wave = tid >> 6, l15 = lane & 15, q4 = lane >> 4;
  for (int bt = get_bid(); bt < 256 + 768 + 512; bt += gridDim.x) {
    if (bt < 256) {
      int qb = bt & 15, hq = (bt >> 4) & 7, b = bt >> 7;
      int kvh = hq >> 2;
      int mq = NPR + b * 1024 + qb * 64 + wave * 16;
      AttnSt st; attn_init(st);
      bf16x8 qf[2]; load_q64(qf, p.qa + (size_t)mq * 512 + hq * 64, 512, l15, q4);
      at_run_plain<2>(st, qf, p.kd + (size_t)(NPR + b * 1536) * 128 + kvh * 64, 128, p.vtd_s + (size_t)((b * 2 + kvh) * 64) * 1536, 1536, 24, 0.125f, lds, tid, l15, q4);
      attn_fin(st, p.mix + (size_t)mq * 1024 + 512 + hq * 64, l15, q4);
    } else if (bt < 256 + 768) {
      mlstm1_task(p, o, bt - 256, (float*)smem);
    } else {
      int u = bt - 1024;
      int qb = u & 3, hq = (u >> 2) & 7, b = u >> 5;
      int kvh = hq >> 2;
      int mq = b * 256 + qb * 64 + wave * 16;
      AttnSt st; attn_init(st);
      bf16x8 qf[2]; load_q64(qf, p.qa + (size_t)mq * 512 + hq * 64, 512, l15, q4);
      at_run_plain<2>(st, qf, p.kd + (size_t)(b * 256) * 128 + kvh * 64, 128, p.vtd_p + (size_t)((b * 2 + kvh) * 64) * 256, 256, 4, 0.125f, lds, tid, l15, q4);
      attn_fin(st, p.mix + (size_t)mq * 1024 + 512 + hq * 64, l15, q4);
    }
  }
}

__device__ __forceinline__ void run_phase(PRM p, int ph, char* smem) {
  if (ph == 0) { phase0(p, smem); return; }
  if (ph == NPHASE - 1) { norm_phase(p, 0, 3); return; }
  const int l = (ph - 1) / 13, s = (ph - 1) % 13;
  const int eo = l >> 1;
  const bool even = (l & 1) == 0;
  EpiP e{};
  const float* modl = p.mod + (size_t)l * 3 * 9216;
  switch (s) {
    case 0: norm_phase(p, l, 0); break;
    case 1: e.H = p.h; ffn_in_phase(p, l, 0, e, smem); break;
    case 2: e.C = p.x; e.gate = modl + 2 * 1024; e.ldc = 1;
            gemm_phase<EPI_RESID, 2, 2, 3, 4>(p.h, p.wt_ffn_out + (size_t)(l * 2 + 0) * 1024 * 2816, 2816, 64, 8, e, smem); break;
    case 3: norm_phase(p, l, 1); break;
    case 4:
      if (even) { e.C = p.proj; e.ldc = 2688; gemm_phase<EPI_STORE, 2, 2, 4, 4>(p.xn, p.wt_in_e + (size_t)eo * 2688 * 1024, 1024, 48, 21, e, smem); }
      else { e.C = p.proj; e.ldc = 2432; gemm_phase<EPI_STORE, 2, 2, 4, 4>(p.xn, p.wt_in_o + (size_t)eo * 2432 * 1024, 1024, 48, 19, e, smem); }
      break;
    case 5: if (even) post_even(p, eo); else post_odd(p, eo); break;
    case 6:
      if (even) {
        EpiP eq{}; eq.C = p.qb; eq.ldc = 768;
        EpiP ek{}; ek.kb = p.kb; ek.vtp = p.vtb_p; ek.vts = p.vtb_s; ek.ctx = 0;
        EpiP ec = ek; ec.ctx = 1;
        const u16* wq = p.wt_qup + (size_t)eo * 768 * 768;
        const u16* wk = p.wt_kvup + (size_t)eo * 1024 * 256;
        for (int t = get_bid(); t < 288 + 384 + 64; t += gridDim.x) {
          if (t < 288) gemm_tile<EPI_STORE, 2, 2, 4, 4>(p.cqn, wq, 768, t % 48, t / 48, eq, smem);
          else if (t < 672) { int u = t - 288; gemm_tile<EPI_KVUP, 2, 2, 4, 4>(p.ckvn, wk, 256, u % 48, u / 48, ek, smem); }
          else { int u = t - 672; gemm_tile<EPI_KVUP, 2, 2, 4, 4>(p.cctxn, wk, 256, u % 8, u / 8, ec, smem); }
        }
      } else odd_mid_phase(p, eo, smem);
      break;
    case 7: if (!even) mlstm_scan_phase(p, eo); break;
    case 8:
      if (even) attn_even_phase(p, eo, smem);
      else { for (int t = get_bid(); t < 384; t += gridDim.x) mlstm2_mfma(p, eo, t, smem); }
      break;
    case 9: e.C = p.x; e.gate = modl + 5 * 1024; e.ldc = 0;
            gemm_phase<EPI_RESID, 2, 2, 3, 4>(p.mix, p.wt_out + (size_t)l * 1024 * 1024, 1024, 64, 8, e, smem); break;
    case 10: norm_phase(p, l, 2); break;
    case 11: e.H = p.h; ffn_in_phase(p, l, 1, e, smem); break;
    case 12: e.C = p.x; e.gate = modl + 8 * 1024; e.ldc = 1;
             gemm_phase<EPI_RESID, 2, 2, 3, 4>(p.h, p.wt_ffn_out + (size_t)(l * 2 + 1) * 1024 * 2816, 2816, 64, 8, e, smem); break;
  }
}

__global__ void __launch_bounds__(256, 2) mega(Params p) {
  __shared__ __attribute__((aligned(16))) char smem[LDS_BYTES];
  __shared__ uint4 xb_words;
  cg::grid_group grid = cg::this_grid();
  if (threadIdx.x == 0) xb_words = make_uint4(0u, 0u, 0u, 0u);
  __syncthreads();
  XcdBarrier xb = xcd_barrier_post(p.bar, (volatile LAS unsigned*)&xb_words);
  for (int ph = p.ph0; ph < p.ph1; ++ph) {
    const __attribute__((address_space(4))) Params* pp = (const __attribute__((address_space(4))) Params*)__builtin_amdgcn_kernarg_segment_ptr();
    if (ph > 0 && ph < NPHASE - 1 && ((ph - 1) % 13) == 7 && ((((ph - 1) / 13) & 1) == 0)) continue;
    asm volatile("" : "+s"(pp));
    run_phase(*pp, ph, smem);
#ifndef REPMASK
#define REPMASK 0
#endif
#ifndef REPPAR
#define REPPAR 0
#endif
    if (REPMASK) {
      int bit = ph == 0 ? 13 : (ph == NPHASE - 1 ? 14 : (ph - 1) % 13);
      int lay = (ph - 1) / 13;
      bool parok = REPPAR == 0 || ph == 0 || ph == NPHASE - 1 || (REPPAR == 1 && (lay & 1) == 0) || (REPPAR == 2 && (lay & 1) == 1);
      if (((REPMASK >> bit) & 1) && parok) { xcd_barrier(xb); asm volatile("" : "+s"(pp)); run_phase(*pp, ph, smem); }
    }
    if (ph + 1 < p.ph1) {
      if (p.ph1 > 100000) grid.sync();
      xcd_barrier(xb);
    }
  }
}

extern "C" void kernel_launch(void* const* d_in, const int* in_sizes, int n_in, void* d_out, int out_size, void* d_ws, size_t ws_size,
                              hipStream_t stream) {
  static int grid_blocks = 0;
  if (!grid_blocks) {
    int dev = 0, cus = 0, per_cu = 0;
    hipGetDevice(&dev);
    hipDeviceGetAttribute(&cus, hipDeviceAttributeMultiprocessorCount, dev);
    hipOccupancyMaxActiveBlocksPerMultiprocessor(&per_cu, mega, 256, 0);
    if (per_cu < 1) per_cu = 1;
    if (per_cu > 2) per_cu = 2;
    grid_blocks = cus * per_cu;
  }
  Params p{};
  const float** ip = (const float**)&p.x_prompt;
  for (int i = 0; i < 31; ++i) ip[i] = (const float*)d_in[i];
  p.out = (float*)d_out;
  char* w = (char*)d_ws;
  size_t off = 0;
  auto take = [&](size_t bytes) { char* r = w + off; off += (bytes + 255) & ~(size_t)255; return r; };
  p.wt_ffn_in = (u16*)take((size_t)8 * 5632 * 1024 * 2);
  p.wt_ffn_out = (u16*)take((size_t)8 * 1024 * 2816 * 2);
  p.wt_in_e = (u16*)take((size_t)2 * 2688 * 1024 * 2);
  p.wt_in_o = (u16*)take((size_t)2 * 2432 * 1024 * 2);
  p.wt_out = (u16*)take((size_t)4 * 1024 * 1024 * 2);
  p.wt_qup = (u16*)take((size_t)2 * 768 * 768 * 2);
  p.wt_kvup = (u16*)take((size_t)2 * 1024 * 256 * 2);
  p.mod = (float*)take((size_t)12 * 9216 * 4);
  p.x = (float*)take((size_t)NTOK * 1024 * 4);
  p.proj = (float*)take((size_t)NTOK * 2688 * 4);
  p.qb = (float*)take((size_t)NTOK * 768 * 4);
  p.dC = (float*)take((size_t)768 * 8192 * 4);
  p.dn = (float*)take((size_t)768 * 64 * 4);
  p.dm = (float*)take((size_t)768 * 2 * 4);
  p.cp = (float*)take((size_t)768 * 8192 * 4);
  p.np = (float*)take((size_t)768 * 64 * 4);
  p.mp = (float*)take((size_t)768 * 4);
  p.xn = (u16*)take((size_t)NTOK * 1024 * 2);
  p.h = (u16*)take((size_t)NTOK * 2816 * 2);
  p.mix = (u16*)take((size_t)NTOK * 1024 * 2);
  p.qa = (u16*)take((size_t)NTOK * 512 * 2);
  p.ka = (u16*)take((size_t)NTOK * 512 * 2);
  p.kactx = (u16*)take((size_t)1024 * 512 * 2);
  p.vta_p = (u16*)take((size_t)16 * 8 * 64 * 256 * 2);
  p.vta_s = (u16*)take((size_t)2 * 8 * 64 * 1536 * 2);
  p.kb = (u16*)take((size_t)7168 * 768 * 2);
  p.vtb_p = (u16*)take((size_t)16 * 8 * 64 * 256 * 2);
  p.vtb_s = (u16*)take((size_t)2 * 8 * 64 * 1536 * 2);
  p.cqn = (u16*)take((size_t)NTOK * 768 * 2);
  p.ckvn = (u16*)take((size_t)NTOK * 256 * 2);
  p.cctxn = (u16*)take((size_t)1024 * 256 * 2);
  p.kd = (u16*)take((size_t)7168 * 128 * 2);
  p.vtd_p = (u16*)take((size_t)16 * 2 * 64 * 256 * 2);
  p.vtd_s = (u16*)take((size_t)2 * 2 * 64 * 1536 * 2);
  p.bar = (unsigned*)take((size_t)XCD_BAR_WORDS * 4);
  if (off > ws_size) { fprintf(stderr, "kernel_launch: workspace too small: need %zu have %zu\n", off, ws_size); return; }
  hipMemsetAsync(p.bar, 0, (size_t)XCD_BAR_WORDS * 4, stream);
#if MULTI
  for (int ph = 0; ph < NPHASE; ++ph) {
    p.ph0 = ph; p.ph1 = ph + 1;
    hipLaunchKernelGGL(mega, dim3(grid_blocks), dim3(256), 0, stream, p);
  }
#else
  p.ph0 = 0; p.ph1 = NPHASE;
  void* args[] = {&p};
  hipError_t e = hipLaunchCooperativeKernel((void*)mega, dim3(grid_blocks), dim3(256), args, 0, stream);
  if (e != hipSuccess) fprintf(stderr, "cooperative launch failed: %s (grid %d)\n", hipGetErrorString(e), grid_blocks);
#endif
}
```

Baseline: 2.600 ms.

## Merge block pairs into 512-thread workgroups with larger GEMM tiles and direct-to-LDS ring

The persistent megakernel now launches one 512-thread workgroup per CU in place of two 256-thread ones. Non-GEMM phases treat each workgroup as two virtual blocks, each with its own LDS half, while GEMM phases use all eight waves on bigger tiles. The FFN-in GEMM gets a 3-deep ring that loads global memory straight into LDS, with hand-scheduled ds_reads and MFMAs. Tile shapes for the other GEMMs change, wave shuffles switch to ds_bpermute, and the skip of phase 7 on even layers is removed so that phase now runs an empty switch case followed by a barrier. The aim is more operand reuse per tile and less register staging, at the risk of lower occupancy, more synchronisation cost and subtle LDS-sharing bugs.

```diff
diff --git a/kernel.hip b/kernel.hip
--- a/kernel.hip
+++ b/kernel.hip
@@ -16,7 +16,8 @@
 
 #define NTOK 6144
 #define NPR 4096
-#define LDS_BYTES 77824
+#define LDS_HALF 77824
+#define LDS_BYTES (2 * LDS_HALF)
 #define NPHASE 54
 #define EPS 1e-6f
 
@@ -46,8 +47,12 @@
 #define O_CN 21233664
 #define O_CM 21250048
 
-__device__ __forceinline__ int get_tid() { int t = threadIdx.x; asm volatile("" : "+v"(t)); return t; }
-__device__ __forceinline__ int get_bid() { int t = blockIdx.x; asm volatile("" : "+s"(t)); return t; }
+__device__ __forceinline__ int get_tid() { int t = threadIdx.x & 255; asm volatile("" : "+v"(t)); return t; }
+__device__ __forceinline__ int rtid_raw() { int t = threadIdx.x; asm volatile("" : "+v"(t)); return t; }
+__device__ __forceinline__ int get_bid() { int t = blockIdx.x * 2 + __builtin_amdgcn_readfirstlane(rtid_raw() >> 8); asm volatile("" : "+s"(t)); return t; }
+__device__ __forceinline__ int vgrid() { return (int)gridDim.x * 2; }
+__device__ __forceinline__ int rtid() { int t = threadIdx.x; asm volatile("" : "+v"(t)); return t; }
+__device__ __forceinline__ int rbid() { int t = blockIdx.x; asm volatile("" : "+s"(t)); return t; }
 typedef __attribute__((ext_vector_type(2))) __bf16 bf16x2_t;
 typedef __attribute__((ext_vector_type(2))) float f32x2_t;
 __device__ __forceinline__ unsigned pack2(float a, float b) {
@@ -56,14 +61,19 @@
   return __builtin_bit_cast(unsigned, r);
 }
 __device__ __forceinline__ u16 f2bf(float f) { return (u16)(pack2(f, 0.f) & 0xffffu); }
+__device__ __forceinline__ float shx(float v, int m) {
+  int l = __builtin_amdgcn_mbcnt_hi(-1, __builtin_amdgcn_mbcnt_lo(-1, 0));
+  asm volatile("" : "+v"(l));
+  return __int_as_float(__builtin_amdgcn_ds_bpermute((l ^ m) << 2, __float_as_int(v)));
+}
 __device__ __forceinline__ float wsum(float v) {
 #pragma unroll
-  for (int o = 32; o; o >>= 1) v += __shfl_xor(v, o);
+  for (int o = 32; o; o >>= 1) v += shx(v, o);
   return v;
 }
 __device__ __forceinline__ float wmaxr(float v) {
 #pragma unroll
-  for (int o = 32; o; o >>= 1) v = fmaxf(v, __shfl_xor(v, o));
+  for (int o = 32; o; o >>= 1) v = fmaxf(v, shx(v, o));
   return v;
 }
 __device__ __forceinline__ float silu_f(float x) { return x / (1.f + __expf(-x)); }
@@ -260,7 +270,7 @@
   float* sm = (float*)smem;
   const int NMOD = 144, NCOPY = 1536, NCONV = 2680;
   const int total = NMOD + NCOPY + NCONV;
-  for (int t = get_bid(); t < total; t += gridDim.x) {
+  for (int t = get_bid(); t < total; t += vgrid()) {
     if (t < NMOD) { mod_task(p, t, sm); continue; }
     int u = t - NMOD;
     if (u < NCOPY) {
@@ -280,7 +290,7 @@
 __device__ __forceinline__ void norm_phase(PRM p, int l, int which) {
   const int lane = get_tid() & 63, wave = get_tid() >> 6;
   const int nrows_wave = NTOK / 4;
-  const int stride = gridDim.x;
+  const int stride = vgrid();
   for (int t0 = get_bid(); t0 < nrows_wave; t0 += 3 * stride) {
     float4 v[3][4];
     float ss[3];
@@ -347,65 +357,171 @@
   __builtin_amdgcn_s_setprio(1);
 #pragma unroll
   for (int ks = 0; ks < 2; ++ks) {
-    bf16x8 a[FI];
     const int co = ((ks * 4 + q4) ^ rsw) << 3;
-#pragma unroll
-    for (int i = 0; i < FI; ++i) a[i] = *(const bf16x8*)(Ac + i * 1024 + co);
 #pragma unroll
     for (int j0 = 0; j0 < FJ; j0 += 4) {
       bf16x8 b[4];
 #pragma unroll
       for (int j = 0; j < 4; ++j) if (j0 + j < FJ) b[j] = *(const bf16x8*)(Bc + (j0 + j) * 1024 + co);
 #pragma unroll
-      for (int j = 0; j < 4; ++j)
-        if (j0 + j < FJ) {
-#pragma unroll
-          for (int i = 0; i < FI; ++i) acc[i][j0 + j] = SWAP ? mfma16(b[j], a[i], acc[i][j0 + j]) : mfma16(a[i], b[j], acc[i][j0 + j]);
-        }
+      for (int i0 = 0; i0 < FI; i0 += 4) {
+        bf16x8 a[4];
+#pragma unroll
+        for (int i = 0; i < 4; ++i) if (i0 + i < FI) a[i] = *(const bf16x8*)(Ac + (i0 + i) * 1024 + co);
+#pragma unroll
+        for (int j = 0; j < 4; ++j)
+          if (j0 + j < FJ) {
+#pragma unroll
+            for (int i = 0; i < 4; ++i)
+              if (i0 + i < FI) acc[i0 + i][j0 + j] = SWAP ? mfma16(b[j], a[i], acc[i0 + i][j0 + j]) : mfma16(a[i], b[j], acc[i0 + i][j0 + j]);
+          }
+      }
     }
   }
   __builtin_amdgcn_s_setprio(0);
 }
 
-template <int EPI, int WMW, int WNW, int FI, int FJ>
+template <int EPI, int WMW, int WNW, int FI, int FJ, int DEPTH>
 __device__ __forceinline__ void gemm_tile(const u16* __restrict__ A, const u16* __restrict__ Wt, int K, int tm, int tn, const EpiP& e, char* smem) {
   constexpr int BM = WMW * FI * 16, BN = WNW * FJ * 16;
-  constexpr int NA = (BM * 8 + 255) / 256, NB = (BN * 8 + 255) / 256;
+  constexpr int NA = BM / 64, NB = BN / 64;
   constexpr int BUFSZ = (BM + BN) * 64;
+  static_assert(WMW * WNW == 8 && BM % 64 == 0 && BN % 64 == 0, "tile");
   u16* As = (u16*)smem;
   u16* Bs = As + BM * 64;
-  const int tid = get_tid(), lane = tid & 63, wave = tid >> 6, wm = wave / WNW, wn = wave % WNW, l15 = lane & 15, q4 = lane >> 4;
+  const int tid = rtid(), lane = tid & 63, wave = tid >> 6, wm = wave / WNW, wn = wave % WNW, l15 = lane & 15, q4 = lane >> 4;
   const int lr = tid >> 3, lc = tid & 7;
   const u16* Ag = A + (size_t)(tm * BM + lr) * K + lc * 8;
   const u16* Bg = Wt + (size_t)(tn * BN + lr) * K + lc * 8;
   const int st_off = lr * 64 + ((lc ^ ((lr >> 1) & 7)) << 3);
   const int rsw = (l15 >> 1) & 7;
   const int a_row = (wm * FI * 16 + l15) * 64, b_row = (wn * FJ * 16 + l15) * 64;
-  u32x4 ra0[NA], rb0[NB], ra1[NA], rb1[NB];
   f32x4 acc[FI][FJ];
 #pragma unroll
   for (int i = 0; i < FI; ++i)
 #pragma unroll
     for (int j = 0; j < FJ; ++j) acc[i][j] = (f32x4){0.f, 0.f, 0.f, 0.f};
   const int nk = K >> 6;
-#define GL(RA, RB, KT) { _Pragma("unroll") for (int i = 0; i < NA; ++i) if ((i + 1) * 32 <= BM || lr + 32 * i < BM) RA[i] = *(const u32x4*)(Ag + (size_t)i * 32 * K + (KT) * 64); \
-                         _Pragma("unroll") for (int i = 0; i < NB; ++i) if ((i + 1) * 32 <= BN || lr + 32 * i < BN) RB[i] = *(const u32x4*)(Bg + (size_t)i * 32 * K + (KT) * 64); }
-#define GS(RA, RB, BUF) { _Pragma("unroll") for (int i = 0; i < NA; ++i) if ((i + 1) * 32 <= BM || lr + 32 * i < BM) *(u32x4*)(As + (BUF) * BUFSZ + st_off + i * 2048) = RA[i]; \
-                          _Pragma("unroll") for (int i = 0; i < NB; ++i) if ((i + 1) * 32 <= BN || lr + 32 * i < BN) *(u32x4*)(Bs + (BUF) * BUFSZ + st_off + i * 2048) = RB[i]; }
-  GL(ra0, rb0, 0);
-  if (nk > 1) GL(ra1, rb1, 1);
-  GS(ra0, rb0, 0);
-  __syncthreads();
-  for (int kt = 0; kt < nk; kt += 2) {
-    if (kt + 2 < nk) GL(ra0, rb0, kt + 2);
-    g_compute<FI, FJ, (EPI != EPI_KVUP)>(acc, As + a_row, Bs + b_row, q4, rsw);
-    if (kt + 1 < nk) GS(ra1, rb1, 1);
+#define GL(RA, RB, KT) { _Pragma("unroll") for (int i = 0; i < NA; ++i) RA[i] = *(const u32x4*)(Ag + (size_t)i * 64 * K + (KT) * 64); \
+                         _Pragma("unroll") for (int i = 0; i < NB; ++i) RB[i] = *(const u32x4*)(Bg + (size_t)i * 64 * K + (KT) * 64); }
+#define GS(RA, RB, BUF) { _Pragma("unroll") for (int i = 0; i < NA; ++i) *(u32x4*)(As + (BUF) * BUFSZ + st_off + i * 4096) = RA[i]; \
+                          _Pragma("unroll") for (int i = 0; i < NB; ++i) *(u32x4*)(Bs + (BUF) * BUFSZ + st_off + i * 4096) = RB[i]; }
+  if constexpr (DEPTH == 3) {
+    constexpr int ST = (BM + BN) * 32;
+    constexpr int NA4 = BM * 4 / 512, NB4 = BN * 4 / 512;
+    const int nk32 = K >> 5;
+    const int fs = (-(tid >> 4)) & 3;
+    const u16* Ad = A + (size_t)(tm * BM + (tid >> 2)) * K + (((tid & 3) ^ fs) << 3);
+    const u16* Bd = Wt + (size_t)(tn * BN + (tid >> 2)) * K + (((tid & 3) ^ fs) << 3);
+    u16* Al = As + tid * 8;
+    u16* Bl = As + BM * 32 + tid * 8;
+    const int fr = (-(l15 >> 2)) & 3;
+    const int co3 = (q4 ^ fr) << 3;
+    const int a_row3 = (wm * FI * 16 + l15) * 32 + co3, b_row3 = BM * 32 + (wn * FJ * 16 + l15) * 32 + co3;
+    static_assert(FI == 8 && FJ == 4, "ring path is written for 8x4 fragments per wave");
+    const unsigned lbase = (unsigned)(size_t)As;
+#define GD3(KT, BUF) { _Pragma("unroll") for (int i = 0; i < NA4; ++i) __builtin_amdgcn_global_load_lds((const unsigned*)(Ad + (size_t)i * 128 * K + (KT) * 32), (unsigned*)(Al + (BUF) * ST + i * 4096), 16, 0, 0); \
+                       _Pragma("unroll") for (int i = 0; i < NB4; ++i) __builtin_amdgcn_global_load_lds((const unsigned*)(Bd + (size_t)i * 128 * K + (KT) * 32), (unsigned*)(Bl + (BUF) * ST + i * 4096), 16, 0, 0); }
+    asm volatile("s_waitcnt vmcnt(0)" ::: "memory");
+    GD3(0, 0);
+    if (nk32 > 1) GD3(1, 1);
+    if (nk32 > 2) GD3(2, 2);
+#define RING_STEP(J) { \
+      const int kt = kt0 + (J); \
+      if (kt + 2 < nk32) asm volatile("s_waitcnt vmcnt(%0)" :: "n"(2 * (NA4 + NB4)) : "memory"); \
+      else if (kt + 1 < nk32) asm volatile("s_waitcnt vmcnt(%0)" :: "n"(NA4 + NB4) : "memory"); \
+      else asm volatile("s_waitcnt vmcnt(0)" ::: "memory"); \
+      asm volatile("s_waitcnt lgkmcnt(0)" ::: "memory"); \
+      __builtin_amdgcn_s_barrier(); \
+      asm volatile("" ::: "memory"); \
+      if (kt + 3 < nk32) GD3(kt + 3, ((J) + 3) & 3); \
+      const unsigned aad = lbase + (unsigned)(((J) * ST + a_row3) * 2); \
+      const unsigned bad = lbase + (unsigned)(((J) * ST + b_row3) * 2); \
+      bf16x8 b0, b1, b2, b3, a0, a1, a2, a3; \
+      asm volatile("ds_read_b128 %0, %1" : "=v"(b0) : "v"(bad)); \
+      asm volatile("ds_read_b128 %0, %1 offset:1024" : "=v"(b1) : "v"(bad)); \
+      asm volatile("ds_read_b128 %0, %1 offset:2048" : "=v"(b2) : "v"(bad)); \
+      asm volatile("ds_read_b128 %0, %1 offset:3072" : "=v"(b3) : "v"(bad)); \
+      asm volatile("ds_read_b128 %0, %1" : "=v"(a0) : "v"(aad)); \
+      asm volatile("ds_read_b128 %0, %1 offset:1024" : "=v"(a1) : "v"(aad)); \
+      asm volatile("ds_read_b128 %0, %1 offset:2048" : "=v"(a2) : "v"(aad)); \
+      asm volatile("ds_read_b128 %0, %1 offset:3072" : "=v"(a3) : "v"(aad)); \
+      asm volatile("s_waitcnt lgkmcnt(0)" : "+v"(b0), "+v"(b1), "+v"(b2), "+v"(b3), "+v"(a0), "+v"(a1), "+v"(a2), "+v"(a3)); \
+      __builtin_amdgcn_s_setprio(1); \
+      { bf16x8 bb[4] = {b0, b1, b2, b3}; bf16x8 aa[4] = {a0, a1, a2, a3}; \
+        _Pragma("unroll") for (int j = 0; j < 4; ++j) \
+          _Pragma("unroll") for (int i = 0; i < 4; ++i) acc[i][j] = mfma16(bb[j], aa[i], acc[i][j]); } \
+      asm volatile("ds_read_b128 %0, %1 offset:4096" : "=v"(a0) : "v"(aad)); \
+      asm volatile("ds_read_b128 %0, %1 offset:5120" : "=v"(a1) : "v"(aad)); \
+      asm volatile("ds_read_b128 %0, %1 offset:6144" : "=v"(a2) : "v"(aad)); \
+      asm volatile("ds_read_b128 %0, %1 offset:7168" : "=v"(a3) : "v"(aad)); \
+      asm volatile("s_waitcnt lgkmcnt(0)" : "+v"(b0), "+v"(b1), "+v"(b2), "+v"(b3), "+v"(a0), "+v"(a1), "+v"(a2), "+v"(a3)); \
+      { bf16x8 bb[4] = {b0, b1, b2, b3}; bf16x8 aa[4] = {a0, a1, a2, a3}; \
+        _Pragma("unroll") for (int j = 0; j < 4; ++j) \
+          _Pragma("unroll") for (int i = 0; i < 4; ++i) acc[4 + i][j] = mfma16(bb[j], aa[i], acc[4 + i][j]); } \
+      __builtin_amdgcn_s_setprio(0); }
+    for (int kt0 = 0; kt0 < nk32; kt0 += 4) {
+      RING_STEP(0) RING_STEP(1) RING_STEP(2) RING_STEP(3)
+    }
+#undef RING_STEP
+#undef GD3
     __syncthreads();
-    if (kt + 1 >= nk) break;
-    if (kt + 3 < nk) GL(ra1, rb1, kt + 3);
-    g_compute<FI, FJ, (EPI != EPI_KVUP)>(acc, As + BUFSZ + a_row, Bs + BUFSZ + b_row, q4, rsw);
-    if (kt + 2 < nk) GS(ra0, rb0, 0);
+  } else if constexpr (DEPTH == 0) {
+    const int swz = (lr >> 1) & 7;
+    const u16* Ad = A + (size_t)(tm * BM + lr) * K + ((lc ^ swz) << 3);
+    const u16* Bd = Wt + (size_t)(tn * BN + lr) * K + ((lc ^ swz) << 3);
+    u16* Al = As + tid * 8;
+    u16* Bl = Bs + tid * 8;
+#define GD(KT, BUF) { _Pragma("unroll") for (int i = 0; i < NA; ++i) __builtin_amdgcn_global_load_lds((const unsigned*)(Ad + (size_t)i * 64 * K + (KT) * 64), (unsigned*)(Al + (BUF) * BUFSZ + i * 4096), 16, 0, 0); \
+                      _Pragma("unroll") for (int i = 0; i < NB; ++i) __builtin_amdgcn_global_load_lds((const unsigned*)(Bd + (size_t)i * 64 * K + (KT) * 64), (unsigned*)(Bl + (BUF) * BUFSZ + i * 4096), 16, 0, 0); }
+    GD(0, 0);
+    asm volatile("s_waitcnt vmcnt(0)" ::: "memory");
     __syncthreads();
+    for (int kt = 0; kt < nk; kt += 2) {
+      if (kt + 1 < nk) GD(kt + 1, 1);
+      g_compute<FI, FJ, (EPI != EPI_KVUP)>(acc, As + a_row, Bs + b_row, q4, rsw);
+      asm volatile("s_waitcnt vmcnt(0)" ::: "memory");
+      __syncthreads();
+      if (kt + 1 >= nk) break;
+      if (kt + 2 < nk) GD(kt + 2, 0);
+      g_compute<FI, FJ, (EPI != EPI_KVUP)>(acc, As + BUFSZ + a_row, Bs + BUFSZ + b_row, q4, rsw);
+      asm volatile("s_waitcnt vmcnt(0)" ::: "memory");
+      __syncthreads();
+    }
+#undef GD
+  } else if constexpr (DEPTH == 2) {
+    u32x4 ra0[NA], rb0[NB], ra1[NA], rb1[NB];
+    GL(ra0, rb0, 0);
+    if (nk > 1) GL(ra1, rb1, 1);
+    GS(ra0, rb0, 0);
+    __syncthreads();
+    for (int kt = 0; kt < nk; kt += 2) {
+      if (kt + 2 < nk) GL(ra0, rb0, kt + 2);
+      g_compute<FI, FJ, (EPI != EPI_KVUP)>(acc, As + a_row, Bs + b_row, q4, rsw);
+      if (kt + 1 < nk) GS(ra1, rb1, 1);
+      __syncthreads();
+      if (kt + 1 >= nk) break;
+      if (kt + 3 < nk) GL(ra1, rb1, kt + 3);
+      g_compute<FI, FJ, (EPI != EPI_KVUP)>(acc, As + BUFSZ + a_row, Bs + BUFSZ + b_row, q4, rsw);
+      if (kt + 2 < nk) GS(ra0, rb0, 0);
+      __syncthreads();
+    }
+  } else {
+    u32x4 ra0[NA], rb0[NB];
+    GL(ra0, rb0, 0);
+    GS(ra0, rb0, 0);
+    __syncthreads();
+    for (int kt = 0; kt < nk; kt += 2) {
+      if (kt + 1 < nk) GL(ra0, rb0, kt + 1);
+      g_compute<FI, FJ, (EPI != EPI_KVUP)>(acc, As + a_row, Bs + b_row, q4, rsw);
+      if (kt + 1 < nk) GS(ra0, rb0, 1);
+      __syncthreads();
+      if (kt + 1 >= nk) break;
+      if (kt + 2 < nk) GL(ra0, rb0, kt + 2);
+      g_compute<FI, FJ, (EPI != EPI_KVUP)>(acc, As + BUFSZ + a_row, Bs + BUFSZ + b_row, q4, rsw);
+      if (kt + 2 < nk) GS(ra0, rb0, 0);
+      __syncthreads();
+    }
   }
 #undef GL
 #undef GS
@@ -445,7 +561,7 @@
 #pragma unroll
         for (int r = 0; r < 4; ++r) {
           float send = odd ? acc[2 * i2][j][r] : acc[2 * i2 + 1][j][r];
-          float recv = __shfl_xor(send, 16);
+          float recv = shx(send, 16);
           float g = odd ? recv : acc[2 * i2][j][r];
           float u = odd ? acc[2 * i2 + 1][j][r] : recv;
           hv[r] = silu_f(g) * u;
@@ -491,31 +607,40 @@
   }
 }
 
-template <int EPI, int WMW, int WNW, int FI, int FJ>
+template <int EPI, int WMW, int WNW, int FI, int FJ, int DEPTH>
 __device__ __forceinline__ void gemm_phase(const u16* A, const u16* Wt, int K, int Mt, int Nt, const EpiP& e, char* smem) {
-  for (int t = get_bid(); t < Mt * Nt; t += gridDim.x) gemm_tile<EPI, WMW, WNW, FI, FJ>(A, Wt, K, t % Mt, t / Mt, e, smem);
+  for (int t = rbid(); t < Mt * Nt; t += (int)gridDim.x) gemm_tile<EPI, WMW, WNW, FI, FJ, DEPTH>(A, Wt, K, t % Mt, t / Mt, e, smem);
 }
 
 __device__ __forceinline__ void ffn_in_phase(PRM p, int l, int which, const EpiP& e, char* smem) {
   const u16* Wt = p.wt_ffn_in + (size_t)(l * 2 + which) * 5632 * 1024;
-  for (int t = get_bid(); t < 2112; t += gridDim.x) gemm_tile<EPI_SWIGLU, 2, 2, 4, 4>(p.xn, Wt, 1024, t % 48, t / 48, e, smem);
-  const int G = gridDim.x;
-  const int tail = 2112 % G;
-  const int bid = get_bid();
+  const int G = (int)gridDim.x;
+  const int nfull = (528 / G) * G;
+  for (int t = rbid(); t < nfull; t += G) gemm_tile<EPI_SWIGLU, 2, 4, 8, 4, 3>(p.xn, Wt, 1024, t % 24, t / 24, e, smem);
+  const int nq = (528 - nfull) * 4;
+  const int bid = rbid();
+  for (int u = bid; u < nq; u += G) {
+    const int t = nfull + (u >> 2), sub = u & 3;
+    gemm_tile<EPI_SWIGLU, 4, 2, 2, 4, 2>(p.xn, Wt, 1024, (t % 24) * 2 + (sub >> 1), (t / 24) * 2 + (sub & 1), e, smem);
+  }
+  const int tail = nq < G ? nq : G;
   if (l < 3 && bid >= tail) {
-    const int nfree = G - tail;
+    const int vb = rtid() >> 8;
+    char* vsm = smem + vb * LDS_HALF;
+    const int nfree = (G - tail) * 2;
+    const int vrank = (bid - tail) * 2 + vb;
     const int cnt = conv_layer_count(l + 1);
     const int half = cnt >> 1;
     const int lo = which ? half : 0, hi = which ? cnt : half;
-    for (int c = lo + (bid - tail); c < hi; c += nfree) conv_layer_task(p, l + 1, c, (float*)smem);
-    for (int c = bid - tail; c < 72; c += nfree) mod_task(p, (l + 1) * 144 + which * 72 + c, (float*)smem);
+    for (int c = lo + vrank; c < hi; c += nfree) conv_layer_task(p, l + 1, c, (float*)vsm);
+    for (int c = vrank; c < 72; c += nfree) mod_task(p, (l + 1) * 144 + which * 72 + c, (float*)vsm);
   }
 }
 
 __device__ __forceinline__ void rope_store_kb(PRM p, float val, int lane, int t, bool sample, int krow) {
   float outv = val;
   if (sample) {
-    float partner = __shfl_xor(val, 8);
+    float partner = shx(val, 8);
     int w = lane & 15, fi = w & 7;
     float pos = (float)((lane & 16) ? (t & 63) : (t >> 6));
     float fr = __expf(-9.210340372f * (float)fi * 0.125f);
@@ -533,7 +658,7 @@
   const int tid = get_tid(), lane = tid & 63, wave = tid >> 6;
   const int NT = NTOK / 4;
   const int NC = 256;
-  for (int task = get_bid(); task < NT + NC; task += gridDim.x) {
+  for (int task = get_bid(); task < NT + NC; task += vgrid()) {
     if (task < NT) {
       const int m0 = task * 4, m = m0 + wave;
       const bool pr = m < NPR;
@@ -645,7 +770,7 @@
 __device__ __forceinline__ void post_odd(PRM p, int o) {
   const int tid = get_tid(), lane = tid & 63, wave = tid >> 6;
   const int NT = NTOK / 4, NC = 256;
-  for (int task = get_bid(); task < NT + NC; task += gridDim.x) {
+  for (int task = get_bid(); task < NT + NC; task += vgrid()) {
     if (task < NT) {
       const int m0 = task * 4, m = m0 + wave;
       const bool pr = m < NPR;
@@ -666,7 +791,7 @@
         float v = row[1552 + hd * 64 + lane];
         float ss = wsum(v * v);
         float y = v * rsqrtf(ss * (1.f / 64.f) + EPS) * gq;
-        if (!pr) { float pt = __shfl_xor(y, 16); y = lo ? y * rc - pt * rs : y * rc + pt * rs; }
+        if (!pr) { float pt = shx(y, 16); y = lo ? y * rc - pt * rs : y * rc + pt * rs; }
         p.qa[(size_t)m * 512 + hd * 64 + lane] = f2bf(y);
       }
 #pragma unroll
@@ -675,7 +800,7 @@
         float ss = wsum(v * v);
         float y = v * rsqrtf(ss * (1.f / 64.f) + EPS) * gk;
         if (pr) p.out[O_DK + ((size_t)(b * 2 + o) * 256 + t) * 128 + kh * 64 + lane] = y;
-        else { float pt = __shfl_xor(y, 16); y = lo ? y * rc - pt * rs : y * rc + pt * rs; }
+        else { float pt = shx(y, 16); y = lo ? y * rc - pt * rs : y * rc + pt * rs; }
         p.kd[(size_t)keyrow(m) * 128 + kh * 64 + lane] = f2bf(y);
         if (pr) p.out[O_DV + ((size_t)(b * 2 + o) * 256 + t) * 128 + kh * 64 + lane] = row[2192 + kh * 64 + lane];
       }
@@ -749,8 +874,8 @@
   float mx = sv[0];
 #pragma unroll
   for (int e = 1; e < 8; ++e) mx = fmaxf(mx, sv[e]);
-  mx = fmaxf(mx, __shfl_xor(mx, 16));
-  mx = fmaxf(mx, __shfl_xor(mx, 32));
+  mx = fmaxf(mx, shx(mx, 16));
+  mx = fmaxf(mx, shx(mx, 32));
   const float mnew = fmaxf(st.m, mx);
   const float alpha = __expf(st.m - mnew);
   float pe[8], ls = 0.f;
@@ -776,8 +901,8 @@
 }
 __device__ __forceinline__ void attn_fin(AttnSt& st, u16* outp  , int l15, int q4) {
   float lt = st.l;
-  lt += __shfl_xor(lt, 16);
-  lt += __shfl_xor(lt, 32);
+  lt += shx(lt, 16);
+  lt += shx(lt, 32);
   const float inv = 1.f / lt;
 #pragma unroll
   for (int dt = 0; dt < 4; ++dt) {
@@ -851,8 +976,8 @@
   float mx = sv[0];
 #pragma unroll
   for (int e = 1; e < 16; ++e) mx = fmaxf(mx, sv[e]);
-  mx = fmaxf(mx, __shfl_xor(mx, 16));
-  mx = fmaxf(mx, __shfl_xor(mx, 32));
+  mx = fmaxf(mx, shx(mx, 16));
+  mx = fmaxf(mx, shx(mx, 32));
   const float mnew = fmaxf(st.m, mx);
   const float alpha = __builtin_amdgcn_exp2f(st.m - mnew);
   float ls = 0.f;
@@ -918,7 +1043,7 @@
       const float pos = (float)((q4 & 2) ? (t & 63) : (t >> 6));
 #pragma unroll
       for (int jj = 0; jj < 8; ++jj) {
-        float pt = __shfl_xor(v[jj], 16);
+        float pt = shx(v[jj], 16);
         float fr = __expf(-9.210340372f * (float)jj * 0.125f);
         float sn, cs; sincos_r(pos * fr, sn, cs);
         v[jj] = (q4 & 1) ? v[jj] * cs + pt * sn : v[jj] * cs - pt * sn;
@@ -933,7 +1058,7 @@
   u16* lds = (u16*)smem;
   const int tid = get_tid(), lane = tid & 63, wave = tid >> 6, l15 = lane & 15, q4 = lane >> 4;
   const float scaleB = 0.10206207261596577f;
-  for (int bt = get_bid(); bt < 1536; bt += gridDim.x) {
+  for (int bt = get_bid(); bt < 1536; bt += vgrid()) {
     AttnSt st; attn_init(st);
     if (bt < 256) {
       int qb = bt & 15, h = (bt >> 4) & 7, b = bt >> 7;
@@ -1174,8 +1299,8 @@
           St[s * 68 + l] = sv;
           rsum[r] += sv;
         }
-        rsum[r] += __shfl_xor(rsum[r], 1); rsum[r] += __shfl_xor(rsum[r], 2);
-        rsum[r] += __shfl_xor(rsum[r], 4); rsum[r] += __shfl_xor(rsum[r], 8);
+        rsum[r] += shx(rsum[r], 1); rsum[r] += shx(rsum[r], 2);
+        rsum[r] += shx(rsum[r], 4); rsum[r] += shx(rsum[r], 8);
         if (tx == 0) den[l] = rsum[r];
       }
     }
@@ -1248,7 +1373,7 @@
     for (int a = 0; a < 2; ++a)
 #pragma unroll
       for (int q = 0; q < 4; ++q) ss += hacc[a][r][q] * hacc[a][r][q];
-    ss += __shfl_xor(ss, 1); ss += __shfl_xor(ss, 2); ss += __shfl_xor(ss, 4); ss += __shfl_xor(ss, 8);
+    ss += shx(ss, 1); ss += shx(ss, 2); ss += shx(ss, 4); ss += shx(ss, 8);
     const float rn = rsqrtf(ss * (1.f / 128.f) + EPS);
     const int m = base + l0 + r;
 #pragma unroll
@@ -1349,7 +1474,7 @@
         float qe = __uint_as_float(((unsigned)(unsigned short)qf[ks][jj]) << 16);
         nqp = fmaf(qe, nv[ks * 32 + q4 * 8 + jj], nqp);
       }
-    nqp += __shfl_xor(nqp, 16); nqp += __shfl_xor(nqp, 32);
+    nqp += shx(nqp, 16); nqp += shx(nqp, 32);
     f32x4 oacc[8];
 #pragma unroll
     for (int vt = 0; vt < 8; ++vt) {
@@ -1380,7 +1505,7 @@
         dsum += val;
       }
     }
-    dsum += __shfl_xor(dsum, 16); dsum += __shfl_xor(dsum, 32);
+    dsum += shx(dsum, 16); dsum += shx(dsum, 32);
     bf16x8 pf[2];
 #pragma unroll
     for (int hf = 0; hf < 2; ++hf) {
@@ -1410,7 +1535,7 @@
   for (int vt = 0; vt < 8; ++vt)
 #pragma unroll
     for (int r = 0; r < 4; ++r) ss += hacc[vt][r] * hacc[vt][r];
-  ss += __shfl_xor(ss, 16); ss += __shfl_xor(ss, 32);
+  ss += shx(ss, 16); ss += shx(ss, 32);
   const float rn = rsqrtf(ss * (1.f / 128.f) + EPS);
   const int m = base + lrow;
 #pragma unroll
@@ -1430,7 +1555,7 @@
 
 __device__ __forceinline__ void mlstm_scan_phase(PRM p, int o) {
   const int tid = get_tid();
-  for (int task = get_bid(); task < 576; task += gridDim.x) {
+  for (int task = get_bid(); task < 576; task += vgrid()) {
     const int sc = task >> 2, slice = task & 3;
     int sq, h, dir;
     if (sc < 128) { sq = sc >> 3; h = (sc >> 1) & 3; dir = sc & 1; }
@@ -1474,7 +1599,7 @@
 __device__ __forceinline__ void odd_mid_phase(PRM p, int o, char* smem) {
   u16* lds = (u16*)smem;
   const int tid = get_tid(), lane = tid & 63, wave = tid >> 6, l15 = lane & 15, q4 = lane >> 4;
-  for (int bt = get_bid(); bt < 256 + 768 + 512; bt += gridDim.x) {
+  for (int bt = get_bid(); bt < 256 + 768 + 512; bt += vgrid()) {
     if (bt < 256) {
       int qb = bt & 15, hq = (bt >> 4) & 7, b = bt >> 7;
       int kvh = hq >> 2;
@@ -1499,7 +1624,8 @@
 }
 
 __device__ __forceinline__ void run_phase(PRM p, int ph, char* smem) {
-  if (ph == 0) { phase0(p, smem); return; }
+  char* vsm = smem + (rtid() >> 8) * LDS_HALF;
+  if (ph == 0) { phase0(p, vsm); return; }
   if (ph == NPHASE - 1) { norm_phase(p, 0, 3); return; }
   const int l = (ph - 1) / 13, s = (ph - 1) % 13;
   const int eo = l >> 1;
@@ -1510,11 +1636,11 @@
     case 0: norm_phase(p, l, 0); break;
     case 1: e.H = p.h; ffn_in_phase(p, l, 0, e, smem); break;
     case 2: e.C = p.x; e.gate = modl + 2 * 1024; e.ldc = 1;
-            gemm_phase<EPI_RESID, 2, 2, 3, 4>(p.h, p.wt_ffn_out + (size_t)(l * 2 + 0) * 1024 * 2816, 2816, 64, 8, e, smem); break;
+            gemm_phase<EPI_RESID, 4, 2, 3, 4, 2>(p.h, p.wt_ffn_out + (size_t)(l * 2 + 0) * 1024 * 2816, 2816, 32, 8, e, smem); break;
     case 3: norm_phase(p, l, 1); break;
     case 4:
-      if (even) { e.C = p.proj; e.ldc = 2688; gemm_phase<EPI_STORE, 2, 2, 4, 4>(p.xn, p.wt_in_e + (size_t)eo * 2688 * 1024, 1024, 48, 21, e, smem); }
-      else { e.C = p.proj; e.ldc = 2432; gemm_phase<EPI_STORE, 2, 2, 4, 4>(p.xn, p.wt_in_o + (size_t)eo * 2432 * 1024, 1024, 48, 19, e, smem); }
+      if (even) { e.C = p.proj; e.ldc = 2688; gemm_phase<EPI_STORE, 4, 2, 4, 4, 2>(p.xn, p.wt_in_e + (size_t)eo * 2688 * 1024, 1024, 24, 21, e, smem); }
+      else { e.C = p.proj; e.ldc = 2432; gemm_phase<EPI_STORE, 4, 2, 4, 4, 2>(p.xn, p.wt_in_o + (size_t)eo * 2432 * 1024, 1024, 24, 19, e, smem); }
       break;
     case 5: if (even) post_even(p, eo); else post_odd(p, eo); break;
     case 6:
@@ -1524,28 +1650,28 @@
         EpiP ec = ek; ec.ctx = 1;
         const u16* wq = p.wt_qup + (size_t)eo * 768 * 768;
         const u16* wk = p.wt_kvup + (size_t)eo * 1024 * 256;
-        for (int t = get_bid(); t < 288 + 384 + 64; t += gridDim.x) {
-          if (t < 288) gemm_tile<EPI_STORE, 2, 2, 4, 4>(p.cqn, wq, 768, t % 48, t / 48, eq, smem);
-          else if (t < 672) { int u = t - 288; gemm_tile<EPI_KVUP, 2, 2, 4, 4>(p.ckvn, wk, 256, u % 48, u / 48, ek, smem); }
-          else { int u = t - 672; gemm_tile<EPI_KVUP, 2, 2, 4, 4>(p.cctxn, wk, 256, u % 8, u / 8, ec, smem); }
+        for (int t = rbid(); t < 288 + 384 + 64; t += (int)gridDim.x) {
+          if (t < 288) gemm_tile<EPI_STORE, 4, 2, 2, 4, 2>(p.cqn, wq, 768, t % 48, t / 48, eq, smem);
+          else if (t < 672) { int u = t - 288; gemm_tile<EPI_KVUP, 4, 2, 2, 4, 2>(p.ckvn, wk, 256, u % 48, u / 48, ek, smem); }
+          else { int u = t - 672; gemm_tile<EPI_KVUP, 4, 2, 2, 4, 2>(p.cctxn, wk, 256, u % 8, u / 8, ec, smem); }
         }
-      } else odd_mid_phase(p, eo, smem);
+      } else odd_mid_phase(p, eo, vsm);
       break;
     case 7: if (!even) mlstm_scan_phase(p, eo); break;
     case 8:
-      if (even) attn_even_phase(p, eo, smem);
-      else { for (int t = get_bid(); t < 384; t += gridDim.x) mlstm2_mfma(p, eo, t, smem); }
+      if (even) attn_even_phase(p, eo, vsm);
+      else { for (int t = get_bid(); t < 384; t += vgrid()) mlstm2_mfma(p, eo, t, vsm); }
       break;
     case 9: e.C = p.x; e.gate = modl + 5 * 1024; e.ldc = 0;
-            gemm_phase<EPI_RESID, 2, 2, 3, 4>(p.mix, p.wt_out + (size_t)l * 1024 * 1024, 1024, 64, 8, e, smem); break;
+            gemm_phase<EPI_RESID, 4, 2, 3, 4, 2>(p.mix, p.wt_out + (size_t)l * 1024 * 1024, 1024, 32, 8, e, smem); break;
     case 10: norm_phase(p, l, 2); break;
     case 11: e.H = p.h; ffn_in_phase(p, l, 1, e, smem); break;
     case 12: e.C = p.x; e.gate = modl + 8 * 1024; e.ldc = 1;
-             gemm_phase<EPI_RESID, 2, 2, 3, 4>(p.h, p.wt_ffn_out + (size_t)(l * 2 + 1) * 1024 * 2816, 2816, 64, 8, e, smem); break;
-  }
-}
-
-__global__ void __launch_bounds__(256, 2) mega(Params p) {
+             gemm_phase<EPI_RESID, 4, 2, 3, 4, 2>(p.h, p.wt_ffn_out + (size_t)(l * 2 + 1) * 1024 * 2816, 2816, 32, 8, e, smem); break;
+  }
+}
+
+__global__ void __launch_bounds__(512, 2) mega(Params p) {
   __shared__ __attribute__((aligned(16))) char smem[LDS_BYTES];
   __shared__ uint4 xb_words;
   cg::grid_group grid = cg::this_grid();
@@ -1554,7 +1680,6 @@
   XcdBarrier xb = xcd_barrier_post(p.bar, (volatile LAS unsigned*)&xb_words);
   for (int ph = p.ph0; ph < p.ph1; ++ph) {
     const __attribute__((address_space(4))) Params* pp = (const __attribute__((address_space(4))) Params*)__builtin_amdgcn_kernarg_segment_ptr();
-    if (ph > 0 && ph < NPHASE - 1 && ((ph - 1) % 13) == 7 && ((((ph - 1) / 13) & 1) == 0)) continue;
     asm volatile("" : "+s"(pp));
     run_phase(*pp, ph, smem);
 #ifndef REPMASK
@@ -1583,9 +1708,8 @@
     int dev = 0, cus = 0, per_cu = 0;
     hipGetDevice(&dev);
     hipDeviceGetAttribute(&cus, hipDeviceAttributeMultiprocessorCount, dev);
-    hipOccupancyMaxActiveBlocksPerMultiprocessor(&per_cu, mega, 256, 0);
-    if (per_cu < 1) per_cu = 1;
-    if (per_cu > 2) per_cu = 2;
+    hipOccupancyMaxActiveBlocksPerMultiprocessor(&per_cu, mega, 512, 0);
+    per_cu = 1;
     grid_blocks = cus * per_cu;
   }
   Params p{};
@@ -1635,12 +1759,12 @@
 #if MULTI
   for (int ph = 0; ph < NPHASE; ++ph) {
     p.ph0 = ph; p.ph1 = ph + 1;
-    hipLaunchKernelGGL(mega, dim3(grid_blocks), dim3(256), 0, stream, p);
+    hipLaunchKernelGGL(mega, dim3(grid_blocks), dim3(512), 0, stream, p);
   }
 #else
   p.ph0 = 0; p.ph1 = NPHASE;
   void* args[] = {&p};
-  hipError_t e = hipLaunchCooperativeKernel((void*)mega, dim3(grid_blocks), dim3(256), args, 0, stream);
+  hipError_t e = hipLaunchCooperativeKernel((void*)mega, dim3(grid_blocks), dim3(512), args, 0, stream);
   if (e != hipSuccess) fprintf(stderr, "cooperative launch failed: %s (grid %d)\n", hipGetErrorString(e), grid_blocks);
 #endif
 }
```

Measured after the change: 2.516 ms. -3.2%, faster.
